# Performance work log

Measured on AMD Instinct MI355X. Metric: run time of the kernel, lower is better.

## Reference

```python
"""Hybrid streaming-encoder trunk: 4 interleaved layers.

Even layers use an S5-style diagonal complex state-space mixer. Odd layers use a
short gated causal convolution mixer. Every layer then applies a 4-head
cross-attention into 256 memory tokens and a squared-ReLU MLP. Each sub-layer is
pre-RMSNorm with a plain residual add, and one final RMSNorm closes the stack.

Inputs:
  x   (BATCH, SEQ, D_MODEL) float32  residual stream
  mem (BATCH, 256, D_MODEL) float32  fixed memory tokens
  plus per-layer parameters, stacked along a leading layer axis.
Output:
  (BATCH, SEQ, D_MODEL)
"""
import math
import jax, jax.numpy as jnp
from jax import lax

D_MODEL = 1024
BATCH = 8
SEQ = 4096
DEPTH = 4

CHUNK = 64
N_MEM = 256
N_MIXERS = 2
SSM_GROUP = 16
SSM_GROUPS = D_MODEL // SSM_GROUP
SSM_STATE = 64
DT_MIN = 1e-3
DT_MAX = 1e-1
CONV_WIDTH = 3
XATTN_HEADS = 4
XATTN_HEAD_DIM = D_MODEL // XATTN_HEADS
MLP_HIDDEN = 4 * D_MODEL
N_SSM_LAYERS = (DEPTH + 1) // 2
N_CONV_LAYERS = DEPTH // 2
NORM_EPS = 1e-6


def _rms_norm(x, g):
    x32 = x.astype(jnp.float32)
    y = x32 * lax.rsqrt(jnp.mean(x32 * x32, axis=-1, keepdims=True) + NORM_EPS)
    return (y * g.astype(jnp.float32)).astype(x.dtype)


def _diag_combine(left, right):
    a1, b1 = left
    a2, b2 = right
    return a1 * a2, a2 * b1 + b2


def _s5_mixer(h, a_re, a_im, log_dt, b_re, b_im, c_re, c_im, d_skip, w_glu):
    """S5 MIMO diagonal ssm per 16-channel group, ZOH discretisation, then GELU + GLU.
    h: (B, S, D). a_*: (G, P). log_dt: (G,). b_*: (G, P, 16). c_*: (G, 16, P)."""
    bsz, seq, dm = h.shape
    n_chunks = seq // CHUNK
    f32 = jnp.float32
    u = h.astype(f32)
    lam = lax.complex(a_re.astype(f32), a_im.astype(f32))
    dt = jnp.exp(log_dt.astype(f32))[:, None]
    a_bar = jnp.exp(lam * dt)
    b = lax.complex(b_re.astype(f32), b_im.astype(f32))
    b_bar = ((a_bar - 1.0) / lam)[:, :, None] * b
    c = lax.complex(c_re.astype(f32), c_im.astype(f32))
    u_chunks = u.reshape(bsz, n_chunks, CHUNK, SSM_GROUPS, SSM_GROUP).transpose(1, 0, 2, 3, 4)
    a_seq = jnp.broadcast_to(a_bar, (CHUNK, bsz, SSM_GROUPS, SSM_STATE))

    def chunk_step(state, u_c):
        bu = jnp.einsum('bcgh,gph->cbgp', u_c.astype(jnp.complex64), b_bar)
        bu = bu.at[0].add(a_bar * state)
        _, states = lax.associative_scan(_diag_combine, (a_seq, bu), axis=0)
        y_c = jnp.einsum('cbgp,ghp->bcgh', states, c).real
        return states[-1], y_c

    state0 = jnp.zeros((bsz, SSM_GROUPS, SSM_STATE), jnp.complex64)
    _, ys = lax.scan(chunk_step, state0, u_chunks)
    y = ys.transpose(1, 0, 2, 3, 4).reshape(bsz, seq, dm) + d_skip.astype(f32) * u
    y = jax.nn.gelu(y).astype(h.dtype)
    val, gate = jnp.split(y @ w_glu, 2, axis=-1)
    return val * jax.nn.sigmoid(gate)


def _short_conv_mixer(h, w_in, conv_w, w_out):
    """y = W_out( B * causal_depthwise_conv3( C * V ) ), where [B | C | V] = h @ w_in."""
    dm = h.shape[-1]
    gate_b, gate_c, v = jnp.split(h @ w_in, 3, axis=-1)
    z = gate_c * v
    z = lax.conv_general_dilated(
        z, conv_w[:, None, :].astype(z.dtype), window_strides=(1,),
        padding=[(CONV_WIDTH - 1, 0)], dimension_numbers=('NWC', 'WIO', 'NWC'),
        feature_group_count=dm)
    return (gate_b * z) @ w_out


def _memory_cross_attention(h, mem_n, w_q, w_kv, w_o):
    bsz, seq, dm = h.shape
    n_mem = mem_n.shape[1]
    q = (h @ w_q).reshape(bsz, seq, XATTN_HEADS, XATTN_HEAD_DIM)
    k, v = jnp.split(mem_n @ w_kv, 2, axis=-1)
    k = k.reshape(bsz, n_mem, XATTN_HEADS, XATTN_HEAD_DIM)
    v = v.reshape(bsz, n_mem, XATTN_HEADS, XATTN_HEAD_DIM)
    s = jnp.einsum('bqhd,bkhd->bhqk', q.astype(jnp.float32), k.astype(jnp.float32)) * (XATTN_HEAD_DIM ** -0.5)
    p = jax.nn.softmax(s, axis=-1)
    o = jnp.einsum('bhqk,bkhd->bqhd', p, v.astype(jnp.float32)).reshape(bsz, seq, dm)
    return o.astype(h.dtype) @ w_o


def _sqrelu_mlp(h, w1, w2):
    a = jax.nn.relu(h @ w1)
    return (a * a) @ w2


def setup_inputs(seed: int = 0) -> dict:
    key = jax.random.key(seed)
    ks = jax.random.split(key, 24)
    f32 = jnp.float32
    D, G, P, H = D_MODEL, SSM_GROUPS, SSM_STATE, SSM_GROUP
    Ls, Lc = N_SSM_LAYERS, N_CONV_LAYERS

    def nrm(k, shape, scale):
        return jax.random.normal(k, shape, f32) * scale

    def gain(k, shape):
        return 1.0 + 0.02 * jax.random.normal(k, shape, f32)

    a_im_base = jnp.pi * jnp.arange(P, dtype=f32)
    return {
        "x": jax.random.normal(ks[0], (BATCH, SEQ, D), f32),
        "mem": jax.random.normal(ks[1], (BATCH, N_MEM, D), f32),
        "mem_norm_g": gain(ks[2], (D,)),
        "mix_norm_g": gain(ks[3], (DEPTH, D)),
        "xattn_norm_g": gain(ks[4], (DEPTH, D)),
        "mlp_norm_g": gain(ks[5], (DEPTH, D)),
        "s5_a_re": -0.5 + 0.01 * jax.random.normal(ks[6], (Ls, G, P), f32),
        "s5_a_im": a_im_base + 0.01 * jax.random.normal(ks[7], (Ls, G, P), f32),
        "s5_log_dt": jax.random.uniform(ks[8], (Ls, G), f32, math.log(DT_MIN), math.log(DT_MAX)),
        "s5_b_re": nrm(ks[9], (Ls, G, P, H), (2.0 * H) ** -0.5),
        "s5_b_im": nrm(ks[10], (Ls, G, P, H), (2.0 * H) ** -0.5),
        "s5_c_re": nrm(ks[11], (Ls, G, H, P), P ** -0.5),
        "s5_c_im": nrm(ks[12], (Ls, G, H, P), P ** -0.5),
        "s5_d": nrm(ks[13], (Ls, D), 1.0),
        "s5_w_glu": nrm(ks[14], (Ls, D, 2 * D), D ** -0.5),
        "conv_w_in": nrm(ks[15], (Lc, D, 3 * D), D ** -0.5),
        "conv_w": nrm(ks[16], (Lc, CONV_WIDTH, D), CONV_WIDTH ** -0.5),
        "conv_w_out": nrm(ks[17], (Lc, D, D), D ** -0.5),
        "xa_w_q": nrm(ks[18], (DEPTH, D, D), D ** -0.5),
        "xa_w_kv": nrm(ks[19], (DEPTH, D, 2 * D), D ** -0.5),
        "xa_w_o": nrm(ks[20], (DEPTH, D, D), D ** -0.5),
        "mlp_w1": nrm(ks[21], (DEPTH, D, MLP_HIDDEN), D ** -0.5),
        "mlp_w2": nrm(ks[22], (DEPTH, MLP_HIDDEN, D), MLP_HIDDEN ** -0.5),
        "final_norm_g": gain(ks[23], (D,)),
    }


def reference(x, mem, mem_norm_g, mix_norm_g, xattn_norm_g, mlp_norm_g,
              s5_a_re, s5_a_im, s5_log_dt, s5_b_re, s5_b_im, s5_c_re, s5_c_im,
              s5_d, s5_w_glu, conv_w_in, conv_w, conv_w_out,
              xa_w_q, xa_w_kv, xa_w_o, mlp_w1, mlp_w2, final_norm_g):
    mem_n = _rms_norm(mem, mem_norm_g)
    for i in range(DEPTH):
        h = _rms_norm(x, mix_norm_g[i])
        j = i // N_MIXERS
        if i % N_MIXERS == 0:
            x = x + _s5_mixer(h, s5_a_re[j], s5_a_im[j], s5_log_dt[j], s5_b_re[j], s5_b_im[j],
                              s5_c_re[j], s5_c_im[j], s5_d[j], s5_w_glu[j])
        else:
            x = x + _short_conv_mixer(h, conv_w_in[j], conv_w[j], conv_w_out[j])
        x = x + _memory_cross_attention(_rms_norm(x, xattn_norm_g[i]), mem_n,
                                        xa_w_q[i], xa_w_kv[i], xa_w_o[i])
        x = x + _sqrelu_mlp(_rms_norm(x, mlp_norm_g[i]), mlp_w1[i], mlp_w2[i])
    return _rms_norm(x, final_norm_g)
```

## Files before the change

### kernel.hip

```cpp
#include <hip/hip_runtime.h>
#include <hip/hip_cooperative_groups.h>
#include <cstdio>
#include <cstdint>
namespace cg = cooperative_groups;

namespace pg8 {
#define PG8_LAS __attribute__((address_space(3)))
typedef unsigned short bf16_t;
typedef short bf16x8 __attribute__((ext_vector_type(8)));
typedef float f32x4 __attribute__((ext_vector_type(4)));
typedef unsigned u32x4 __attribute__((ext_vector_type(4)));
typedef unsigned u32x2 __attribute__((ext_vector_type(2)));
constexpr int BM = 256, BK = 64, HALF = 128, HTB = HALF * BK * 2  , STAGE_BYTES = 8 * HTB, NXCD = 8, WGM = 8;

__host__ __device__ __forceinline__ int lds_byte(int r, int c) { const int st = (r >> 4) * 2 + (c >> 5), rr = r & 15, cc = c & 31, ob = rr * 64 + cc * 2; return st * 1024 + (ob ^ (((ob >> 9) & 1) << 5)); }
__host__ __device__ __forceinline__ void stage_rc(int b, int& R, int& C) { const int st = b / 1024, sb = b % 1024, swz = sb ^ (((sb >> 9) & 1) << 5); R = (st >> 1) * 16 + swz / 64; C = (st & 1) * 32 + (swz % 64) / 2; }
__host__ __device__ __forceinline__ int perm32(int rho) { const int n = rho >> 4, i = rho & 15; return 8 * (i >> 2) + 4 * n + (i & 3); }

struct Unit { int pm, pn; };

struct Order {
    int nM, nN, nwg, G, c; const char* A; const char* B; long am, an, bn, bb, bg;
    __device__ __forceinline__ bool next(int i, Unit& u) const {
        const long L = (long)i * G + c; if (L >= nwg) return false;
        int wgid = (int)L; { const int q = nwg / NXCD, r = nwg % NXCD, xcd = wgid % NXCD, off = wgid / NXCD; wgid = (xcd < r ? xcd * (q + 1) : r * (q + 1) + (xcd - r) * q) + off; }
        const int nig = WGM * nN, gid = wgid / nig, fm = gid * WGM, gsz = (nM - fm) < WGM ? (nM - fm) : WGM;
        u.pm = fm + ((wgid % nig) % gsz); u.pn = (wgid % nig) / gsz; return true;
    }
    __device__ __forceinline__ const char* abase(const Unit& u) const { return A + (long)u.pm * am + (long)u.pn * an; }
    __device__ __forceinline__ const char* bbase(const Unit& u) const { return B + (long)u.pn * bn + (long)(u.pm >> 4) * bb + (long)(u.pm & 63) * bg; }
};

__device__ __forceinline__ unsigned cvt_pk_bf16(float lo, float hi) { unsigned r; asm volatile("v_cvt_pk_bf16_f32 %0, %1, %2" : "=v"(r) : "v"(lo), "v"(hi)); return r; }
__device__ __forceinline__ u32x4 pack8(const f32x4 a, const f32x4 b) { u32x4 w; w.x = cvt_pk_bf16(a[0], a[1]); w.y = cvt_pk_bf16(a[2], a[3]); w.z = cvt_pk_bf16(b[0], b[1]); w.w = cvt_pk_bf16(b[2], b[3]); return w; }
__device__ __forceinline__ float bf_lo(unsigned w) { return __uint_as_float(w << 16); }
__device__ __forceinline__ float bf_hi(unsigned w) { return __uint_as_float(w & 0xffff0000u); }

enum { M_STORE = 0, M_SCALE, M_UP, M_CONVIN, M_RES, M_GLU, M_P, M_O, M_G, M_Y };
__device__ __forceinline__ float gelu_tanh(float y) {
    const float z = 0.7978845608f * (y + 0.044715f * y * y * y);
    const float e = __builtin_amdgcn_exp2f(z * 2.8853900818f);
    const float t = 1.0f - 2.0f * __builtin_amdgcn_rcpf(1.0f + e);
    return 0.5f * y * (1.0f + t);
}
struct Epi {
    static constexpr bool PERM = true;
    int mode, ldc; float mul;
    bf16_t* o0; bf16_t* o1; const float* f0; const float* f1; float* f2; const bf16_t* b0;
    const unsigned long long* sin; unsigned long long* sout;
    __device__ __forceinline__ void operator()(const f32x4 (&acc)[2][2][4][2], const Unit& u, int wr, int wc, int fr, int fq) const {
        const int r0 = u.pm * 256 + wr * 64 + fr;
        const int cw = wc * 32 + 8 * fq;
        if (mode == M_STORE || mode == M_SCALE || mode == M_UP) {
#pragma unroll
            for (int ai = 0; ai < 2; ++ai)
#pragma unroll
                for (int m = 0; m < 4; ++m) { const int row = r0 + ai * 128 + m * 16; float rs = 1.0f;
                    if (mode != M_STORE) rs = __builtin_amdgcn_rsqf((float)sin[row] * (1.0f / (1024.0f * 1048576.0f)) + 1e-6f) * mul;
                    bf16_t* rowp = o0 + (size_t)row * ldc + u.pn * 256 + cw;
#pragma unroll
                    for (int bj = 0; bj < 2; ++bj) { f32x4 v0 = acc[ai][bj][m][0] * rs, v1 = acc[ai][bj][m][1] * rs;
                        if (mode == M_UP) {
#pragma unroll
                            for (int j = 0; j < 4; ++j) { const float a = fmaxf(v0[j], 0.f), b = fmaxf(v1[j], 0.f); v0[j] = a * a; v1[j] = b * b; } }
                        *(u32x4*)(rowp + bj * 128) = pack8(v0, v1); } }
        } else if (mode == M_CONVIN) {
#pragma unroll
            for (int ai = 0; ai < 2; ++ai)
#pragma unroll
                for (int m = 0; m < 4; ++m) { const int row = r0 + ai * 128 + m * 16;
                    const float rs = __builtin_amdgcn_rsqf((float)sin[row] * (1.0f / (1024.0f * 1048576.0f)) + 1e-6f);
                    if (u.pn < 4) { bf16_t* rowp = o0 + (size_t)row * 1024 + u.pn * 256 + cw;
#pragma unroll
                        for (int bj = 0; bj < 2; ++bj) *(u32x4*)(rowp + bj * 128) = pack8(acc[ai][bj][m][0] * rs, acc[ai][bj][m][1] * rs);
                    } else { bf16_t* rowp = o1 + (size_t)row * 1024 + (u.pn - 4) * 128 + cw; const float r2 = rs * rs;
                        *(u32x4*)rowp = pack8(acc[ai][0][m][0] * acc[ai][1][m][0] * r2, acc[ai][0][m][1] * acc[ai][1][m][1] * r2); } }
        } else if (mode == M_RES) {
#pragma unroll
            for (int ai = 0; ai < 2; ++ai)
#pragma unroll
                for (int m = 0; m < 4; ++m) { const int row = r0 + ai * 128 + m * 16; bf16_t* xp = o0 + (size_t)row * 1024 + u.pn * 256 + cw; float ssq = 0.f;
#pragma unroll
                    for (int bj = 0; bj < 2; ++bj) { const u32x4 xw = *(const u32x4*)(xp + bj * 128);
                        f32x4 v0 = acc[ai][bj][m][0], v1 = acc[ai][bj][m][1];
                        v0[0] += bf_lo(xw.x); v0[1] += bf_hi(xw.x); v0[2] += bf_lo(xw.y); v0[3] += bf_hi(xw.y); v1[0] += bf_lo(xw.z); v1[1] += bf_hi(xw.z); v1[2] += bf_lo(xw.w); v1[3] += bf_hi(xw.w);
                        ssq += (v0[0] * v0[0] + v0[1] * v0[1]) + (v0[2] * v0[2] + v0[3] * v0[3]) + (v1[0] * v1[0] + v1[1] * v1[1]) + (v1[2] * v1[2] + v1[3] * v1[3]);
                        *(u32x4*)(xp + bj * 128) = pack8(v0, v1); }
                    if (sout) { ssq += __shfl_xor(ssq, 16); ssq += __shfl_xor(ssq, 32); if (fq == 0) atomicAdd(sout + row, (unsigned long long)(ssq * 1048576.0f + 0.5f)); } }
        } else if (mode == M_GLU) {
#pragma unroll
            for (int ai = 0; ai < 2; ++ai)
#pragma unroll
                for (int m = 0; m < 4; ++m) { const int row = r0 + ai * 128 + m * 16; const size_t off = (size_t)row * 1024 + u.pn * 128 + cw;
                    f32x4 v[2]; float ssq = 0.f;
                    if (f0) { v[0] = *(const f32x4*)(f0 + off); v[1] = *(const f32x4*)(f0 + off + 4); }
                    else { const u32x4 xw = *(const u32x4*)(o0 + off); v[0] = (f32x4){bf_lo(xw.x), bf_hi(xw.x), bf_lo(xw.y), bf_hi(xw.y)}; v[1] = (f32x4){bf_lo(xw.z), bf_hi(xw.z), bf_lo(xw.w), bf_hi(xw.w)}; }
#pragma unroll
                    for (int n = 0; n < 2; ++n) { const f32x4 val = acc[ai][0][m][n], gate = acc[ai][1][m][n];
#pragma unroll
                        for (int j = 0; j < 4; ++j) { const float sg = __builtin_amdgcn_rcpf(1.0f + __builtin_amdgcn_exp2f(-1.4426950409f * gate[j])); v[n][j] += val[j] * sg; ssq += v[n][j] * v[n][j]; } }
                    *(u32x4*)(o0 + off) = pack8(v[0], v[1]);
                    ssq += __shfl_xor(ssq, 16); ssq += __shfl_xor(ssq, 32); if (fq == 0) atomicAdd(sout + row, (unsigned long long)(ssq * 1048576.0f + 0.5f)); }
        } else if (mode == M_P) {
#pragma unroll
            for (int ai = 0; ai < 2; ++ai)
#pragma unroll
                for (int m = 0; m < 4; ++m) { const int row = r0 + ai * 128 + m * 16; bf16_t* rowp = o0 + (size_t)row * 1024 + u.pn * 256 + cw; float s = 0.f;
#pragma unroll
                    for (int bj = 0; bj < 2; ++bj) { f32x4 v0, v1;
#pragma unroll
                        for (int j = 0; j < 4; ++j) { v0[j] = __builtin_amdgcn_exp2f(acc[ai][bj][m][0][j]); v1[j] = __builtin_amdgcn_exp2f(acc[ai][bj][m][1][j]); s += v0[j] + v1[j]; }
                        *(u32x4*)(rowp + bj * 128) = pack8(v0, v1); }
                    s += __shfl_xor(s, 16); s += __shfl_xor(s, 32); if (fq == 0) atomicAdd(sout + (size_t)row * 4 + u.pn, (unsigned long long)(s * 65536.0f + 0.5f)); }
        } else if (mode == M_O) {
#pragma unroll
            for (int ai = 0; ai < 2; ++ai)
#pragma unroll
                for (int m = 0; m < 4; ++m) { const int row = r0 + ai * 128 + m * 16; const float inv = 65536.0f / (float)sin[(size_t)row * 4 + u.pn];
                    bf16_t* rowp = o0 + (size_t)row * 1024 + u.pn * 256 + cw;
#pragma unroll
                    for (int bj = 0; bj < 2; ++bj) *(u32x4*)(rowp + bj * 128) = pack8(acc[ai][bj][m][0] * inv, acc[ai][bj][m][1] * inv); }
        } else if (mode == M_G) {
#pragma unroll
            for (int ai = 0; ai < 2; ++ai)
#pragma unroll
                for (int m = 0; m < 4; ++m) { float* p = f2 + (size_t)(r0 + ai * 128 + m * 16) * 128 + cw;
                    *(f32x4*)p = acc[ai][0][m][0]; *(f32x4*)(p + 4) = acc[ai][0][m][1]; }
        } else {
            const int b = u.pm >> 6, g = u.pm & 63, ho0 = (fq & 1) * 8;
            const f32x4 d0 = *(const f32x4*)(f1 + g * 16 + ho0), d1 = *(const f32x4*)(f1 + g * 16 + ho0 + 4);
#pragma unroll
            for (int ai = 0; ai < 2; ++ai)
#pragma unroll
                for (int m = 0; m < 4; ++m) { const int c = ai * 128 + wr * 64 + m * 16 + fr;
#pragma unroll
                    for (int bj = 0; bj < 2; ++bj) { const int jt = bj * 8 + wc * 2 + (fq >> 1);
                        const u32x4 uw = *(const u32x4*)(b0 + ((size_t)u.pm * 256 + c) * 384 + jt * 16 + ho0);
                        f32x4 v0 = acc[ai][bj][m][0], v1 = acc[ai][bj][m][1];
                        v0[0] += d0[0] * bf_lo(uw.x); v0[1] += d0[1] * bf_hi(uw.x); v0[2] += d0[2] * bf_lo(uw.y); v0[3] += d0[3] * bf_hi(uw.y);
                        v1[0] += d1[0] * bf_lo(uw.z); v1[1] += d1[1] * bf_hi(uw.z); v1[2] += d1[2] * bf_lo(uw.w); v1[3] += d1[3] * bf_hi(uw.w);
#pragma unroll
                        for (int j = 0; j < 4; ++j) { v0[j] = gelu_tanh(v0[j]); v1[j] = gelu_tanh(v1[j]); }
                        *(u32x4*)(o0 + ((size_t)b * 4096 + c * 16 + jt) * 1024 + g * 16 + ho0) = pack8(v0, v1); } }
        }
    }
};

template <class Epi, class Sched, bool ALIGN_EPI = false, bool SP2 = false>
__device__ __forceinline__ void gemm_phase(PG8_LAS unsigned char* lds, const int lda, const int ldb, const int K, const Sched& S, const Epi& E, const int tid) {
    const int wid = __builtin_amdgcn_readfirstlane(tid >> 6), lane = tid & 63, wr = wid >> 2, wc = wid & 3, fr = lane & 15, fq = lane >> 4;
    const int nt = K / BK;
    unsigned voffA[2], voffB[2];
#pragma unroll
    for (int i = 0; i < 2; ++i) { int R, C; stage_rc(tid * 16 + i * 8192, R, C); const int Rb = Epi::PERM ? ((R & ~31) + perm32(R & 31)) : R;
        voffA[i] = (unsigned)(R * lda + C) * 2u; voffB[i] = (unsigned)(Rb * ldb + C) * 2u; }
    const size_t kstep = (size_t)(BK * 2);
    const size_t hstepA = (size_t)HALF * lda * 2, hstepB = (size_t)HALF * ldb * 2;
    const unsigned ldsw = (unsigned)wid * 1024u;
    const int aoff = lds_byte(wr * 64 + fr, fq * 8), boff = lds_byte(wc * 32 + fr, fq * 8);
#define PG8_SA(b, h) (((b) * 2 + (h)) * HTB)
#define PG8_SB(b, h) ((4 + (b) * 2 + (h)) * HTB)
#define PG8_STAGE(bufoff, gbase, voff) do { _Pragma("unroll") for (int _i = 0; _i < 2; ++_i) \
        __builtin_amdgcn_global_load_lds((const unsigned*)((const char*)(gbase) + (voff)[_i]), (PG8_LAS unsigned*)(lds + (bufoff) + ldsw + _i * 8192), 16, 0, 0); } while (0)
#define PG8_LDA(dst, b, h) do { _Pragma("unroll") for (int m = 0; m < 4; ++m) _Pragma("unroll") for (int k = 0; k < 2; ++k) dst[m][k] = *(const PG8_LAS bf16x8*)(lds + PG8_SA(b, h) + aoff + m * 2048 + k * 1024); } while (0)
#define PG8_LDB(dst, b, h) do { _Pragma("unroll") for (int n = 0; n < 2; ++n) _Pragma("unroll") for (int k = 0; k < 2; ++k) dst[n][k] = *(const PG8_LAS bf16x8*)(lds + PG8_SB(b, h) + boff + n * 2048 + k * 1024); } while (0)
#define PG8_MMA(ai, bj, At, Bt) do { __builtin_amdgcn_s_setprio(1); _Pragma("unroll") for (int m = 0; m < 4; ++m) _Pragma("unroll") for (int n = 0; n < 2; ++n) _Pragma("unroll") for (int k = 0; k < 2; ++k) \
        acc[ai][bj][m][n] = __builtin_amdgcn_mfma_f32_16x16x32_bf16(Bt[n][k], At[m][k], acc[ai][bj][m][n], 0, 0, 0); __builtin_amdgcn_s_setprio(0); } while (0)
#define PG8_WAIT_V(n) asm volatile("s_waitcnt vmcnt(" #n ")" ::: "memory")
#define PG8_WAIT_L(n) asm volatile("s_waitcnt lgkmcnt(" #n ")" ::: "memory")
#define PG8_BAR __builtin_amdgcn_s_barrier()
#define PG8_SCHED __builtin_amdgcn_sched_barrier(0)
    Unit cur, nxt; int ui = 0;
    if (!S.next(0, cur)) return;
    f32x4 acc[2][2][4][2];
#pragma unroll
    for (int a = 0; a < 2; ++a)
#pragma unroll
        for (int b = 0; b < 2; ++b)
#pragma unroll
            for (int m = 0; m < 4; ++m)
#pragma unroll
                for (int n = 0; n < 2; ++n) acc[a][b][m][n] = (f32x4){0.f, 0.f, 0.f, 0.f};
    bf16x8 At[4][2], B0[2][2], B1[2][2];
    const char* cA = S.abase(cur); const char* cB = S.bbase(cur);
    if constexpr (SP2) {
        PG8_STAGE(PG8_SB(0, 0), cB, voffB); PG8_STAGE(PG8_SB(0, 1), cB + hstepB, voffB); PG8_STAGE(PG8_SA(0, 0), cA, voffA); PG8_STAGE(PG8_SA(0, 1), cA + hstepA, voffA);
        if (wr == 1) PG8_BAR;
        PG8_WAIT_V(2); PG8_BAR;
        PG8_STAGE(PG8_SB(1, 0), cB + kstep, voffB); PG8_STAGE(PG8_SA(1, 0), cA + kstep, voffA); PG8_STAGE(PG8_SB(1, 1), cB + hstepB + kstep, voffB);
        PG8_WAIT_V(6); PG8_BAR;
    } else {
        PG8_STAGE(PG8_SB(0, 0), cB, voffB); PG8_STAGE(PG8_SA(0, 0), cA, voffA); PG8_STAGE(PG8_SB(0, 1), cB + hstepB, voffB); PG8_STAGE(PG8_SA(0, 1), cA + hstepA, voffA);
        if (wr == 1) PG8_BAR;
        PG8_WAIT_V(4); PG8_BAR;
        PG8_STAGE(PG8_SB(1, 0), cB + kstep, voffB); PG8_STAGE(PG8_SA(1, 0), cA + kstep, voffA); PG8_STAGE(PG8_SB(1, 1), cB + hstepB + kstep, voffB);
        PG8_WAIT_V(6); PG8_BAR;
    }
    for (;;) {
        const bool has_next = S.next(ui + 1, nxt);
        const char* nA = has_next ? S.abase(nxt) : cA; const char* nB = has_next ? S.bbase(nxt) : cB;
        for (int t = 0; t < nt; t += 2) {
            const bool last = (t == nt - 2);
            const char* a1 = cA + (size_t)(t + 1) * kstep;
            const char* a2 = last ? nA : cA + (size_t)(t + 2) * kstep; const char* b2 = last ? nB : cB + (size_t)(t + 2) * kstep;
            const char* a3 = a2 + kstep; const char* b3 = b2 + kstep;
            if constexpr (SP2) {
            PG8_LDB(B0, 0, 0); PG8_LDB(B1, 0, 1); PG8_SCHED; PG8_LDA(At, 0, 0); PG8_STAGE(PG8_SA(1, 1), a1 + hstepA, voffA);
            PG8_WAIT_V(8); PG8_WAIT_L(0); PG8_BAR; PG8_MMA(0, 0, At, B0); PG8_MMA(0, 1, At, B1); PG8_BAR; PG8_SCHED;
            PG8_LDA(At, 0, 1); PG8_STAGE(PG8_SB(0, 0), b2, voffB); PG8_STAGE(PG8_SB(0, 1), b2 + hstepB, voffB); PG8_STAGE(PG8_SA(0, 0), a2, voffA);
            PG8_WAIT_V(8); PG8_WAIT_L(0); PG8_BAR; PG8_MMA(1, 0, At, B0); PG8_MMA(1, 1, At, B1); PG8_BAR; PG8_SCHED;
            PG8_LDB(B0, 1, 0); PG8_LDB(B1, 1, 1); PG8_SCHED; PG8_LDA(At, 1, 0); PG8_STAGE(PG8_SA(0, 1), a2 + hstepA, voffA);
            PG8_WAIT_V(8); PG8_WAIT_L(0); PG8_BAR; PG8_MMA(0, 0, At, B0); PG8_MMA(0, 1, At, B1); PG8_BAR; PG8_SCHED;
            PG8_LDA(At, 1, 1); PG8_STAGE(PG8_SB(1, 0), b3, voffB); PG8_STAGE(PG8_SB(1, 1), b3 + hstepB, voffB); PG8_STAGE(PG8_SA(1, 0), a3, voffA);
            PG8_WAIT_V(8); PG8_WAIT_L(0); PG8_BAR; PG8_MMA(1, 0, At, B0); PG8_MMA(1, 1, At, B1); PG8_BAR; PG8_SCHED;
            } else {
            PG8_LDB(B0, 0, 0); PG8_SCHED; PG8_LDA(At, 0, 0); PG8_STAGE(PG8_SA(1, 1), a1 + hstepA, voffA);
            PG8_WAIT_L(8); PG8_BAR; PG8_WAIT_L(0); PG8_MMA(0, 0, At, B0); PG8_BAR; PG8_SCHED;
            PG8_LDB(B1, 0, 1); PG8_STAGE(PG8_SB(0, 0), b2, voffB);
            PG8_BAR; PG8_WAIT_L(0); PG8_MMA(0, 1, At, B1); PG8_BAR;
            PG8_LDA(At, 0, 1); PG8_STAGE(PG8_SA(0, 0), a2, voffA);
            PG8_BAR; PG8_WAIT_L(0); PG8_MMA(1, 0, At, B0); PG8_BAR; PG8_SCHED;
            PG8_STAGE(PG8_SB(0, 1), b2 + hstepB, voffB);
            PG8_WAIT_V(6); PG8_BAR; PG8_MMA(1, 1, At, B1); PG8_BAR;
            PG8_LDB(B0, 1, 0); PG8_SCHED; PG8_LDA(At, 1, 0); PG8_STAGE(PG8_SA(0, 1), a2 + hstepA, voffA);
            PG8_WAIT_L(8); PG8_BAR; PG8_WAIT_L(0); PG8_MMA(0, 0, At, B0); PG8_BAR; PG8_SCHED;
            PG8_LDB(B1, 1, 1); PG8_STAGE(PG8_SB(1, 0), b3, voffB);
            PG8_BAR; PG8_WAIT_L(0); PG8_MMA(0, 1, At, B1); PG8_BAR;
            PG8_LDA(At, 1, 1); PG8_STAGE(PG8_SA(1, 0), a3, voffA);
            PG8_BAR; PG8_WAIT_L(0); PG8_MMA(1, 0, At, B0); PG8_BAR; PG8_SCHED;
            PG8_STAGE(PG8_SB(1, 1), b3 + hstepB, voffB);
            PG8_WAIT_V(6); PG8_BAR; PG8_MMA(1, 1, At, B1); PG8_BAR;
            }
        }
        if constexpr (ALIGN_EPI) { if (wr == 0) PG8_BAR; }
        { int frv = fr, fqv = fq; asm volatile("" : "+v"(frv), "+v"(fqv)); E(acc, cur, wr, wc, frv, fqv); }
        if (!has_next) break;
#pragma unroll
        for (int a = 0; a < 2; ++a)
#pragma unroll
            for (int b = 0; b < 2; ++b)
#pragma unroll
                for (int m = 0; m < 4; ++m)
#pragma unroll
                    for (int n = 0; n < 2; ++n) acc[a][b][m][n] = (f32x4){0.f, 0.f, 0.f, 0.f};
        cur = nxt; cA = nA; cB = nB; ++ui;
        if constexpr (ALIGN_EPI) { if (wr == 1) PG8_BAR; }
    }
    PG8_WAIT_V(0);
    if constexpr (!ALIGN_EPI) { if (wr == 0) PG8_BAR; }
    PG8_BAR;
#undef PG8_SA
#undef PG8_SB
#undef PG8_STAGE
#undef PG8_LDA
#undef PG8_LDB
#undef PG8_MMA
#undef PG8_WAIT_V
#undef PG8_WAIT_L
#undef PG8_BAR
#undef PG8_SCHED
}
}
using pg8::bf16_t; using pg8::f32x4; using pg8::u32x4; using pg8::u32x2;
#define LAS __attribute__((address_space(3)))

constexpr int BATCH = 8, SEQ = 4096, D = 1024, T = BATCH * SEQ, DEPTH = 4, NMEM = 256, HEADS = 4, HD = 256, FF = 4096;
constexpr int SG = 64, SP = 64, SH = 16, CL = 16, NCH = SEQ / CL;
constexpr int KX = CL * SH + 2 * SP;
constexpr float EPS = 1e-6f;
constexpr int NWAVES = 8, NTHR = 512;
constexpr int LDS_BYTES = 147456;

constexpr size_t MiB = 1u << 20;
constexpr size_t WS_SS = 0;
constexpr size_t WS_L = 4 * MiB;
constexpr size_t WS_ZERO_BYTES = 8 * MiB;
constexpr size_t WS_TAB = 8 * MiB;
constexpr size_t WS_F = 9 * MiB;
constexpr size_t WS_W2X = 14 * MiB;
constexpr size_t WS_MEMN = 26 * MiB;
constexpr size_t WS_KB = 30 * MiB;
constexpr size_t WS_VT = 46 * MiB;
constexpr size_t WS_WGLU = 62 * MiB, WS_WIN = 70 * MiB, WS_WOUT = 82 * MiB, WS_WQ = 86 * MiB, WS_WK = 94 * MiB, WS_WV = 102 * MiB, WS_WO = 110 * MiB, WS_W1 = 118 * MiB, WS_W2 = 150 * MiB;
constexpr size_t WS_XG = 182 * MiB;
constexpr size_t WS_BIG = 246 * MiB;
constexpr size_t WS_BAR = 502 * MiB;
constexpr size_t WS_END = 503 * MiB;
constexpr size_t BG_H = 0, BG_Q = 0, BG_P = 64 * MiB, BG_BC = 0, BG_Z = 64 * MiB, BG_UC = 128 * MiB, BG_UEXT = 0, BG_G = 96 * MiB, BG_Y = 160 * MiB;

struct Args { const float* in[24]; float* out; unsigned char* ws; };

__device__ __forceinline__ float wave_sum(float v) {
#pragma unroll
    for (int o = 1; o < 64; o <<= 1) v += __shfl_xor(v, o);
    return v;
}
__device__ __forceinline__ unsigned f2bf(float f) { unsigned u = __float_as_uint(f); return (u + 0x7fffu + ((u >> 16) & 1u)) >> 16; }
__device__ __forceinline__ unsigned pk2(float lo, float hi) { return f2bf(lo) | (f2bf(hi) << 16); }

__device__ __forceinline__ void transpose_item(const float* W, int K, int N, bf16_t* drow0, int k0, int n0, const float* gain, LAS float* scr, int lane) {
    const float gl = gain ? gain[k0 + lane] : 1.0f;
    float wv[32];
    const float* wp = W + (size_t)(k0 + (lane >> 5)) * N + n0 + (lane & 31);
#pragma unroll
    for (int i = 0; i < 32; ++i) wv[i] = __builtin_nontemporal_load(wp + (size_t)(2 * i) * N);
    asm volatile("" ::: "memory");
#pragma unroll
    for (int i = 0; i < 32; ++i) { const int kk = 2 * i + (lane >> 5); scr[kk * 33 + (lane & 31)] = wv[i] * __shfl(gl, kk); }
    asm volatile("s_waitcnt lgkmcnt(0)" ::: "memory");
    const int c = lane & 7;
#pragma unroll
    for (int j = 0; j < 4; ++j) { const int n = (lane >> 3) + 8 * j; const LAS float* s = scr + (8 * c) * 33 + n;
        u32x4 o; o.x = pk2(s[0 * 33], s[1 * 33]); o.y = pk2(s[2 * 33], s[3 * 33]); o.z = pk2(s[4 * 33], s[5 * 33]); o.w = pk2(s[6 * 33], s[7 * 33]);
        *(u32x4*)(drow0 + (size_t)n * K + k0 + 8 * c) = o; }
    asm volatile("s_waitcnt lgkmcnt(0)" ::: "memory");
}

__device__ __forceinline__ void rms_row(const float* xrow, const float* gain, int lane, f32x4 (&v)[4]) {
    const f32x4* xr = (const f32x4*)xrow + lane; const f32x4* gr = (const f32x4*)gain + lane; float s = 0.f;
#pragma unroll
    for (int j = 0; j < 4; ++j) { v[j] = xr[64 * j]; s += (v[j][0] * v[j][0] + v[j][1] * v[j][1]) + (v[j][2] * v[j][2] + v[j][3] * v[j][3]); }
    const float rstd = 1.0f / sqrtf(wave_sum(s) * (1.0f / D) + EPS);
#pragma unroll
    for (int j = 0; j < 4; ++j) v[j] = v[j] * rstd * gr[64 * j];
}

__device__ __forceinline__ void rms_row_bf(const bf16_t* xrow, const float* gain, int lane, f32x4 (&v)[4]) {
    const u32x2* xr = (const u32x2*)xrow + lane; const f32x4* gr = (const f32x4*)gain + lane; float s = 0.f;
#pragma unroll
    for (int j = 0; j < 4; ++j) { const u32x2 w = xr[64 * j]; v[j] = (f32x4){pg8::bf_lo(w.x), pg8::bf_hi(w.x), pg8::bf_lo(w.y), pg8::bf_hi(w.y)}; s += (v[j][0] * v[j][0] + v[j][1] * v[j][1]) + (v[j][2] * v[j][2] + v[j][3] * v[j][3]); }
    const float rstd = 1.0f / sqrtf(wave_sum(s) * (1.0f / D) + EPS);
#pragma unroll
    for (int j = 0; j < 4; ++j) v[j] = v[j] * rstd * gr[64 * j];
}

template <bool BF> __device__ __forceinline__ void norm_chunk_to_uext(const void* x, const float* gain, bf16_t* uext, int ci, LAS unsigned char* lds, int wave, int lane) {
    const int b = ci >> 8, c = ci & 255; const size_t t0 = (size_t)b * SEQ + c * CL;
    constexpr int PITCH = 2064;
    f32x4 vv[2][4];
#pragma unroll
    for (int r = 0; r < 2; ++r) { const int tok = r * 8 + wave;
        if (BF) { const u32x2* xr = (const u32x2*)((const bf16_t*)x + (t0 + tok) * D) + lane;
#pragma unroll
            for (int j = 0; j < 4; ++j) { const u32x2 w = xr[64 * j]; vv[r][j] = (f32x4){pg8::bf_lo(w.x), pg8::bf_hi(w.x), pg8::bf_lo(w.y), pg8::bf_hi(w.y)}; } }
        else { const f32x4* xr = (const f32x4*)((const float*)x + (t0 + tok) * D) + lane;
#pragma unroll
            for (int j = 0; j < 4; ++j) vv[r][j] = xr[64 * j]; } }
#pragma unroll
    for (int r = 0; r < 2; ++r) { const int tok = r * 8 + wave; float ss = 0.f; const f32x4* gr = (const f32x4*)gain + lane;
#pragma unroll
        for (int j = 0; j < 4; ++j) ss += (vv[r][j][0] * vv[r][j][0] + vv[r][j][1] * vv[r][j][1]) + (vv[r][j][2] * vv[r][j][2] + vv[r][j][3] * vv[r][j][3]);
        const float rstd = 1.0f / sqrtf(wave_sum(ss) * (1.0f / D) + EPS);
#pragma unroll
        for (int j = 0; j < 4; ++j) { const f32x4 v = vv[r][j] * rstd * gr[64 * j]; u32x2 w; w.x = pk2(v[0], v[1]); w.y = pk2(v[2], v[3]); *(LAS u32x2*)(lds + tok * PITCH + (4 * lane + 256 * j) * 2) = w; } }
    __syncthreads();
    const int l32 = lane & 31, tk = l32 >> 1, half = l32 & 1;
#pragma unroll
    for (int gi = 0; gi < 8; gi += 2) { const int g = wave * 8 + gi + (lane >> 5);
        const u32x4 w = *(const LAS u32x4*)(lds + tk * PITCH + (g * 16 + half * 8) * 2);
        *(u32x4*)(uext + ((size_t)(b * 64 + g) * 256 + c) * KX + tk * 16 + half * 8) = w; }
    __syncthreads();
}

struct SsmIn { const float *a_re, *a_im, *log_dt, *b_re, *b_im, *c_re, *c_im; unsigned char* ws; };
__device__ __forceinline__ void build_ssm(const SsmIn& a, int j, int g, LAS unsigned char* lds, int tid) {
    typedef float f32x2 __attribute__((ext_vector_type(2)));
    LAS f32x2* pw = (LAS f32x2*)lds;
    LAS f32x2* bb = (LAS f32x2*)(lds + 8704);
    LAS f32x2* cc = (LAS f32x2*)(lds + 16896);
    LAS float* kk = (LAS float*)(lds + 25088);
    const float* a_re = a.a_re + (size_t)(j * SG + g) * SP; const float* a_im = a.a_im + (size_t)(j * SG + g) * SP;
    const float dt = expf(a.log_dt[j * SG + g]);
    const float* b_re = a.b_re + (size_t)(j * SG + g) * SP * SH; const float* b_im = a.b_im + (size_t)(j * SG + g) * SP * SH;
    const float* c_re = a.c_re + (size_t)(j * SG + g) * SH * SP; const float* c_im = a.c_im + (size_t)(j * SG + g) * SH * SP;
    if (tid < 64) { const float are = a_re[tid], aim = a_im[tid];
        for (int k = 0; k <= 16; ++k) { const float mag = expf(are * dt * (float)k); double ang = (double)aim * (double)dt * (double)k; ang -= 6.283185307179586 * rint(ang * 0.15915494309189535);
            float sn, cs; sincosf((float)ang, &sn, &cs); pw[k * 64 + tid] = (f32x2){mag * cs, mag * sn}; }
        const float mag = expf(are * dt * 1024.0f); double ang = (double)aim * (double)dt * 1024.0; ang -= 6.283185307179586 * rint(ang * 0.15915494309189535);
        float sn, cs; sincosf((float)ang, &sn, &cs);
        f32x4 t; t[0] = pw[16 * 64 + tid].x; t[1] = pw[16 * 64 + tid].y; t[2] = mag * cs; t[3] = mag * sn;
        *(f32x4*)(a.ws + WS_TAB + ((size_t)g * 64 + tid) * 16) = t; }
    __syncthreads();
    for (int idx = tid; idx < 1024; idx += NTHR) { const int p = idx >> 4;
        const float are = a_re[p], aim = a_im[p]; const f32x2 ab = pw[64 + p];
        const float nr = ab.x - 1.0f, ni = ab.y, den = 1.0f / (are * are + aim * aim);
        const float qr = (nr * are + ni * aim) * den, qi = (ni * are - nr * aim) * den;
        const float br = b_re[idx], bi = b_im[idx];
        bb[idx] = (f32x2){qr * br - qi * bi, qr * bi + qi * br};
        cc[idx] = (f32x2){c_re[idx], c_im[idx]}; }
    __syncthreads();
    for (int idx = tid; idx < 4096; idx += NTHR) { const int k = idx >> 8, ho = (idx >> 4) & 15, hi = idx & 15; float s = 0.f;
        for (int p = 0; p < 64; ++p) { const f32x2 c = cc[ho * 64 + p], w = pw[k * 64 + p], bq = bb[p * 16 + hi];
            const float tr = c.x * w.x - c.y * w.y, ti = c.x * w.y + c.y * w.x; s += tr * bq.x - ti * bq.y; }
        kk[idx] = s; }
    __syncthreads();
    unsigned* w2 = (unsigned*)(a.ws + WS_W2X) + (size_t)g * 256 * (KX / 2);
    for (int idx = tid; idx < 256 * (KX / 2); idx += NTHR) { const int n = idx / (KX / 2), kc = (idx % (KX / 2)) * 2, jt = n >> 4, ho = n & 15; float v0, v1;
        if (kc < 256) { const int i = kc >> 4, hi = kc & 15; if (i <= jt) { v0 = kk[((jt - i) * 16 + ho) * 16 + hi]; v1 = kk[((jt - i) * 16 + ho) * 16 + hi + 1]; } else { v0 = 0.f; v1 = 0.f; } }
        else { const int p = (kc - 256) & 63; const f32x2 c0 = cc[ho * 64 + p], c1 = cc[ho * 64 + p + 1], w0 = pw[(jt + 1) * 64 + p], w1 = pw[(jt + 1) * 64 + p + 1];
            if (kc < 320) { v0 = c0.x * w0.x - c0.y * w0.y; v1 = c1.x * w1.x - c1.y * w1.y; } else { v0 = -(c0.x * w0.y + c0.y * w0.x); v1 = -(c1.x * w1.y + c1.y * w1.x); } }
        w2[idx] = pk2(v0, v1); }
    unsigned* fm = (unsigned*)(a.ws + WS_F) + (size_t)g * 128 * 128;
    for (int idx = tid; idx < 128 * 128; idx += NTHR) { const int n = idx >> 7, kc = (idx & 127) * 2, p = n & 63, i = kc >> 4, hi = kc & 15;
        const f32x2 w = pw[(15 - i) * 64 + p], q0 = bb[p * 16 + hi], q1 = bb[p * 16 + hi + 1]; float v0, v1;
        if (n < 64) { v0 = w.x * q0.x - w.y * q0.y; v1 = w.x * q1.x - w.y * q1.y; } else { v0 = w.x * q0.y + w.y * q0.x; v1 = w.x * q1.y + w.y * q1.x; }
        fm[idx] = pk2(v0, v1); }
    __syncthreads();
}

__device__ __forceinline__ void ssm_scan(unsigned char* ws_, LAS unsigned char* lds, const pg8::Order& S, int wave, int lane) {
    struct { unsigned char* ws; } a; a.ws = ws_;
    typedef float f32x2 __attribute__((ext_vector_type(2)));
    LAS f32x2* ex = (LAS f32x2*)lds;
    const float* Gb = (const float*)(a.ws + WS_BIG + BG_G); bf16_t* ue = (bf16_t*)(a.ws + WS_BIG + BG_UEXT);
    for (int i = 0; ; i += 2) {
        pg8::Unit u0, u1; if (!S.next(i, u0)) break; const bool has1 = S.next(i + 1, u1);
        const int bg = (wave >> 2) ? (has1 ? u1.pm : u0.pm) : u0.pm, seg = wave & 3, g = bg & 63, p = lane; const bool live = (wave >> 2) == 0 || has1;
        const f32x4 tb = *(const f32x4*)(a.ws + WS_TAB + ((size_t)g * 64 + p) * 16);
        const float* gp = Gb + ((size_t)bg * 256 + seg * 64) * 128 + p;
        float er = 0.f, ei = 0.f;
        for (int c0 = 0; c0 < 64; c0 += 16) { float gr[16], gi[16];
#pragma unroll
            for (int k = 0; k < 16; ++k) { gr[k] = gp[(size_t)(c0 + k) * 128]; gi[k] = gp[(size_t)(c0 + k) * 128 + 64]; }
#pragma unroll
            for (int k = 0; k < 16; ++k) { const float nr = tb[0] * er - tb[1] * ei + gr[k], ni = tb[0] * ei + tb[1] * er + gi[k]; er = nr; ei = ni; } }
        ex[wave * 64 + p] = (f32x2){er, ei};
        __syncthreads();
        float sr = 0.f, si = 0.f;
        for (int s = 0; s < seg; ++s) { const f32x2 e = ex[((wave & 4) + s) * 64 + p]; const float nr = tb[2] * sr - tb[3] * si + e.x, ni = tb[2] * si + tb[3] * sr + e.y; sr = nr; si = ni; }
        bf16_t* up = ue + ((size_t)bg * 256 + seg * 64) * KX + 256 + p;
        for (int c0 = 0; c0 < 64; c0 += 16) { float gr[16], gi[16];
#pragma unroll
            for (int k = 0; k < 16; ++k) { gr[k] = gp[(size_t)(c0 + k) * 128]; gi[k] = gp[(size_t)(c0 + k) * 128 + 64]; }
#pragma unroll
            for (int k = 0; k < 16; ++k) { if (live) { up[(size_t)(c0 + k) * KX] = (bf16_t)f2bf(sr); up[(size_t)(c0 + k) * KX + 64] = (bf16_t)f2bf(si); }
                const float nr = tb[0] * sr - tb[1] * si + gr[k], ni = tb[0] * si + tb[1] * sr + gi[k]; sr = nr; si = ni; } }
        __syncthreads();
    }
}

#define XB_TMO      128
#define XB_XCNT(j)  (256  + 64 * (j))
#define XB_XSUB(j)  (1280 + 64 * (j))
#define XB_XGEN(j)  (2304 + 64 * (j))
#define XB_TOP      3328
#define XB_TOPGEN   3392
#define XCD_BAR_WORDS 3456
#define XB_SPIN_CAP (1u << 22)
__device__ __forceinline__ unsigned xb_ld(unsigned* p)              { return __hip_atomic_load(p, __ATOMIC_RELAXED, __HIP_MEMORY_SCOPE_AGENT); }
__device__ __forceinline__ unsigned xb_add(unsigned* p, unsigned v) { return __hip_atomic_fetch_add(p, v, __ATOMIC_RELAXED, __HIP_MEMORY_SCOPE_AGENT); }
__device__ __forceinline__ unsigned xb_xcc_id() { return (unsigned)__builtin_amdgcn_s_getreg((3 << 11) | 20) & 0xFu; }
#define XB_SPIN(cond, bar) do { unsigned _sp = 0; while (cond) { __builtin_amdgcn_s_sleep(1); \
    if ((++_sp & 255u) == 0u) { if (xb_ld(&(bar)[XB_TMO])) break; if (_sp > XB_SPIN_CAP) { atomicAdd(&(bar)[XB_TMO], 1u); break; } } } } while (0)
struct XcdBarrier { unsigned* bar; unsigned x; volatile LAS unsigned* st; };
__device__ __forceinline__ XcdBarrier xcd_barrier_post(unsigned* bar, volatile LAS unsigned* st) {
    XcdBarrier b; b.bar = bar; b.x = xb_xcc_id(); b.st = st;
    if (threadIdx.x == 0) (void)xb_add(&bar[XB_XCNT(b.x)], 1u);
    return b;
}
__device__ __forceinline__ void xcd_barrier_complete(unsigned* bar, unsigned x, unsigned& nloc, unsigned& nx) {
    const unsigned G = gridDim.x * gridDim.y * gridDim.z;
    unsigned sum, cnt, mine, sp = 0u;
    for (;;) {
        sum = 0u; cnt = 0u; mine = 0u;
#pragma unroll
        for (unsigned j = 0; j < 16; ++j) { const unsigned c = xb_ld(&bar[XB_XCNT(j)]); sum += c; cnt += (c > 0u) ? 1u : 0u; mine = (j == x) ? c : mine; }
        if (sum == G) break;
        __builtin_amdgcn_s_sleep(1);
        if ((++sp & 255u) == 0u) { if (xb_ld(&bar[XB_TMO])) break; if (sp > XB_SPIN_CAP) { atomicAdd(&bar[XB_TMO], 1u); break; } }
    }
    nloc = mine > 0u ? mine : 1u; nx = cnt > 0u ? cnt : 1u;
}
__device__ __forceinline__ void xcd_barrier(const XcdBarrier& b) {
    asm volatile("s_waitcnt vmcnt(0)" ::: "memory");
    __syncthreads();
    if (threadIdx.x == 0) {
        unsigned* bar = b.bar;
        __builtin_amdgcn_s_waitcnt(0);
        unsigned nloc = b.st[0], nx = b.st[1];
        if (nloc == 0u) { xcd_barrier_complete(bar, b.x, nloc, nx); b.st[0] = nloc; b.st[1] = nx; }
        const unsigned old = xb_add(&bar[XB_XSUB(b.x)], 1u);
        const unsigned gen = old / nloc;
        if (old + 1u == (gen + 1u) * nloc) {
            __builtin_amdgcn_fence(__ATOMIC_RELEASE, "agent");
            asm volatile("s_waitcnt vmcnt(0)" ::: "memory");
            const unsigned og = xb_add(&bar[XB_TOP], 1u);
            const unsigned tg = og / nx;
            if (og + 1u == (tg + 1u) * nx) xb_add(&bar[XB_TOPGEN], 1u);
            else XB_SPIN(xb_ld(&bar[XB_TOPGEN]) == tg, bar);
            __builtin_amdgcn_fence(__ATOMIC_ACQUIRE, "agent");
            xb_add(&bar[XB_XGEN(b.x)], 1u);
            asm volatile("s_waitcnt vmcnt(0)" ::: "memory");
        } else {
            XB_SPIN(xb_ld(&bar[XB_XGEN(b.x)]) == gen, bar);
            __builtin_amdgcn_fence(__ATOMIC_ACQUIRE, "agent");
            asm volatile("s_waitcnt vmcnt(0)" ::: "memory");
        }
    }
    __syncthreads();
}

enum { PH_P0 = 0, PH_KVK, PH_KVV, PH_SSM1, PH_SCAN, PH_SSM3, PH_GLU, PH_Q, PH_SP, PH_OV, PH_WO, PH_UP, PH_DOWN, PH_CONVIN, PH_CONV, PH_CONVOUT, PH_NORM2, PH_FINAL };
constexpr int NPROG = 43;
#ifndef PROBE_REP_MASK
#define PROBE_REP_MASK 0u
#endif
#ifndef PROBE_P0_PARTS
#define PROBE_P0_PARTS 0u
#endif
#ifndef PROBE_SYNC_REP
#define PROBE_SYNC_REP 1
#endif

__global__ void __launch_bounds__(NTHR, 2) mega_fwd(Args a) {
    extern __shared__ __attribute__((aligned(16))) unsigned char lds_raw[];
    cg::grid_group grid = cg::this_grid();
    LAS unsigned char* lds = (LAS unsigned char*)lds_raw;
    const int Gn = gridDim.x, bx = blockIdx.x, wave0 = __builtin_amdgcn_readfirstlane((int)(threadIdx.x >> 6));
    const int vcu = (Gn % 8 == 0) ? (bx % 8) * (Gn / 8) + bx / 8 : bx;
    const int NGW = Gn * NWAVES;
#define AS4 __attribute__((address_space(4)))
    { unsigned char* ws = a.ws;
    if (threadIdx.x < 8) ((LAS unsigned*)(lds + 131072 + 64))[threadIdx.x] = 0u;
    __syncthreads();
    (void)xcd_barrier_post((unsigned*)(ws + WS_BAR), (volatile LAS unsigned*)(lds + 131072 + 64)); }

#pragma nounroll
    for (int pi = 0; pi < NPROG; ++pi) {
        int ph, l = 0;
        if (pi < 3) ph = pi;
        else { int q = pi - 3;
            if (q == 19) ph = PH_NORM2; else if (q == 39) ph = PH_FINAL;
            else { if (q >= 20) { q -= 20; l = 2; } int r = q; if (q >= 10) { r = q - 10; l += 1; }
                if (l & 1) ph = (r < 3) ? PH_CONVIN + r : PH_Q + (r - 3); else ph = (r < 4) ? PH_SSM1 + r : PH_Q + (r - 4); } }
        const int j = l >> 1;
        const AS4 char* kp = (const AS4 char*)__builtin_amdgcn_kernarg_segment_ptr(); asm volatile("" : "+s"(kp));
#define INP(k) (*(const float* const AS4*)(kp + 8 * (k)))
        unsigned char* const ws = *(unsigned char* const AS4*)(kp + 200);
        float* const xres = *(float* const AS4*)(kp + 192);
        bf16_t* const XG = (bf16_t*)(ws + WS_XG);
        unsigned char* const big = ws + WS_BIG;
        int lanev = (int)__builtin_amdgcn_mbcnt_hi(~0u, __builtin_amdgcn_mbcnt_lo(~0u, 0u)); asm volatile("" : "+v"(lanev));
        const int lane = lanev, wave = wave0, tid = wave * 64 + lane, gw = vcu * NWAVES + wave;
        bool is_gemm = true, do_sync = true, local_seam = false;
        pg8::Order S; pg8::Epi E; int lda = D, ldb = D, K = D;
        S.G = Gn; S.c = bx; S.an = 0; S.bb = 0; S.bg = 0; S.nM = T / 256; S.nN = 4; S.A = nullptr; S.B = nullptr; S.am = 256L * D * 2; S.bn = 256L * D * 2;
        E.mode = pg8::M_STORE; E.ldc = D; E.mul = 1.0f; E.o0 = nullptr; E.o1 = nullptr; E.f0 = nullptr; E.f1 = nullptr; E.f2 = nullptr; E.b0 = nullptr; E.sin = nullptr; E.sout = nullptr;
        unsigned long long* const SSb = (unsigned long long*)(ws + WS_SS); unsigned long long* const Lb = (unsigned long long*)(ws + WS_L) + (size_t)l * T * 4;
        const int nrep_ng = ((PROBE_REP_MASK >> ph) & 1u) ? 2 : 1;
#pragma nounroll
        for (int rpn = 0; rpn < nrep_ng; ++rpn)
        switch (ph) {
        case PH_P0: { is_gemm = false;
            { f32x4* z = (f32x4*)ws; const f32x4 zero = {0.f, 0.f, 0.f, 0.f}; for (int i = bx * NTHR + tid; i < (int)(WS_ZERO_BYTES / 16); i += Gn * NTHR) z[i] = zero; }
            LAS float* scr = (LAS float*)(lds + wave * 8448);
#pragma nounroll
            for (int rq = 0; rq < ((PROBE_P0_PARTS & 1u) ? 2 : 1); ++rq)
            for (int it = gw; it < 30720; it += NGW) {
                int r = it, idx, K_ = 1024, N_ = 1024, typ; const float* src; const float* gain = nullptr;
                if (r < 2048) { idx = r >> 10; r &= 1023; src = INP(14) + (size_t)idx * 1024 * 2048; N_ = 2048; typ = 0; }
                else if ((r -= 2048) < 3072) { idx = r / 1536; r %= 1536; src = INP(15) + (size_t)idx * 1024 * 3072; N_ = 3072; typ = 1; gain = INP(3) + (size_t)(2 * idx + 1) * D; }
                else if ((r -= 3072) < 1024) { idx = r >> 9; r &= 511; src = INP(17) + (size_t)idx * 1024 * 1024; typ = 2; }
                else if ((r -= 1024) < 2048) { idx = r >> 9; r &= 511; src = INP(18) + (size_t)idx * 1024 * 1024; typ = 3; gain = INP(4) + (size_t)idx * D; }
                else if ((r -= 2048) < 4096) { idx = r >> 10; r &= 1023; src = INP(19) + (size_t)idx * 1024 * 2048; N_ = 2048; typ = 4; }
                else if ((r -= 4096) < 2048) { idx = r >> 9; r &= 511; src = INP(20) + (size_t)idx * 1024 * 1024; typ = 5; }
                else if ((r -= 2048) < 8192) { idx = r >> 11; r &= 2047; src = INP(21) + (size_t)idx * 1024 * 4096; N_ = 4096; typ = 6; gain = INP(5) + (size_t)idx * D; }
                else { r -= 8192; idx = r >> 11; r &= 2047; src = INP(22) + (size_t)idx * 4096 * 1024; K_ = 4096; typ = 7; }
                const int nblk = N_ / 32, kb = r / nblk, nb = r % nblk, k0 = 64 * kb, n0 = 32 * nb; bf16_t* dst;
                switch (typ) {
                case 0: { const int n1 = n0 & 1023, row = (n1 >> 7) * 256 + (n0 >= 1024 ? 128 : 0) + (n1 & 127); dst = (bf16_t*)(ws + WS_WGLU) + ((size_t)idx * 2048 + row) * 1024; } break;
                case 1: { int row; if (n0 < 1024) row = n0; else { const int n1 = (n0 - 1024) & 1023; row = 1024 + (n1 >> 7) * 256 + (n0 >= 2048 ? 128 : 0) + (n1 & 127); } dst = (bf16_t*)(ws + WS_WIN) + ((size_t)idx * 3072 + row) * 1024; } break;
                case 2: dst = (bf16_t*)(ws + WS_WOUT) + ((size_t)idx * 1024 + n0) * 1024; break;
                case 3: dst = (bf16_t*)(ws + WS_WQ) + ((size_t)idx * 1024 + n0) * 1024; break;
                case 4: dst = (n0 < 1024) ? (bf16_t*)(ws + WS_WK) + ((size_t)idx * 1024 + n0) * 1024 : (bf16_t*)(ws + WS_WV) + ((size_t)idx * 1024 + n0 - 1024) * 1024; break;
                case 5: dst = (bf16_t*)(ws + WS_WO) + ((size_t)idx * 1024 + n0) * 1024; break;
                case 6: dst = (bf16_t*)(ws + WS_W1) + ((size_t)idx * 4096 + n0) * 1024; break;
                default: dst = (bf16_t*)(ws + WS_W2) + ((size_t)idx * 1024 + n0) * 4096; break;
                }
                transpose_item(src, K_, N_, dst, k0, n0, gain, scr, lane);
            }
            for (int m = gw; m < BATCH * NMEM; m += NGW) { f32x4 v[4]; rms_row(INP(1) + (size_t)m * D, INP(2), lane, v); u32x2* o = (u32x2*)((bf16_t*)(ws + WS_MEMN) + (size_t)m * D) + lane;
#pragma unroll
                for (int jj = 0; jj < 4; ++jj) { u32x2 w; w.x = pk2(v[jj][0], v[jj][1]); w.y = pk2(v[jj][2], v[jj][3]); o[64 * jj] = w; } }
            __syncthreads();
#pragma nounroll
            for (int rq = 0; rq < ((PROBE_P0_PARTS & 2u) ? 2 : 1); ++rq)
            for (int ci = bx; ci < BATCH * NCH; ci += Gn) norm_chunk_to_uext<false>(INP(0), INP(3), (bf16_t*)(big + BG_UEXT), ci, lds, wave, lane);
            { SsmIn si{INP(6), INP(7), INP(8), INP(9), INP(10), INP(11), INP(12), ws}; for (int rq = 0; rq < ((PROBE_P0_PARTS & 4u) ? 2 : 1); ++rq) for (int g = bx; g < SG; g += Gn) build_ssm(si, 0, g, lds, tid); }
        } break;
        case PH_KVK: S.nM = BATCH * NMEM / 256; S.nN = 16; S.A = (const char*)(ws + WS_MEMN); S.B = (const char*)(ws + WS_WK); E.o0 = (bf16_t*)(ws + WS_KB); E.ldc = 4096; do_sync = false; break;
        case PH_KVV: S.nM = 16; S.nN = BATCH * NMEM / 256; S.A = (const char*)(ws + WS_WV); S.B = (const char*)(ws + WS_MEMN); E.o0 = (bf16_t*)(ws + WS_VT); E.ldc = 2048; S.c = (bx + Gn / 2) % Gn; do_sync = false; break;
        case PH_SSM1: S.nM = BATCH * SG; S.nN = 1; S.A = (const char*)(big + BG_UEXT); S.am = 256L * KX * 2; S.B = (const char*)(ws + WS_F); S.bn = 0; S.bg = 128L * 256 * 2; lda = KX; ldb = 256; K = 256;
            E.mode = pg8::M_G; E.f2 = (float*)(big + BG_G); local_seam = true; break;
        case PH_SCAN: is_gemm = false; local_seam = true; S.nM = BATCH * SG; S.nN = 1; S.nwg = S.nM; ssm_scan(ws, lds, S, wave, lane); break;
        case PH_SSM3: S.nM = BATCH * SG; S.nN = 1; S.A = (const char*)(big + BG_UEXT); S.am = 256L * KX * 2; S.B = (const char*)(ws + WS_W2X); S.bn = 0; S.bg = 256L * KX * 2; lda = KX; ldb = KX; K = KX;
            E.mode = pg8::M_Y; E.o0 = (bf16_t*)(big + BG_Y); E.b0 = (const bf16_t*)(big + BG_UEXT); E.f1 = INP(13) + (size_t)j * D; break;
        case PH_GLU: S.nN = 8; S.A = (const char*)(big + BG_Y); S.B = (const char*)(ws + WS_WGLU + (size_t)j * 2048 * 1024 * 2);
            E.mode = pg8::M_GLU; E.f0 = (l == 0) ? INP(0) : nullptr; E.o0 = XG; E.sout = SSb + (size_t)(l * 3 + 1) * T; break;
        case PH_Q: S.A = (const char*)XG; S.B = (const char*)(ws + WS_WQ + (size_t)l * 1024 * 1024 * 2);
            E.mode = pg8::M_SCALE; E.o0 = (bf16_t*)(big + BG_Q); E.sin = SSb + (size_t)(l * 3 + 1) * T; E.mul = 0.0625f * 1.4426950409f; local_seam = true; break;
        case PH_SP: S.A = (const char*)(big + BG_Q); S.an = 256 * 2; S.B = (const char*)(ws + WS_KB + (size_t)l * 1024 * 2); S.bn = 256 * 2; S.bb = 256L * 4096 * 2; ldb = 4096; K = 256;
            E.mode = pg8::M_P; E.o0 = (bf16_t*)(big + BG_P); E.sout = Lb; local_seam = true; break;
        case PH_OV: S.A = (const char*)(big + BG_P); S.an = 256 * 2; S.B = (const char*)(ws + WS_VT + (size_t)l * 1024 * 2048 * 2); S.bn = 256L * 2048 * 2; S.bb = 256 * 2; ldb = 2048; K = 256;
            E.mode = pg8::M_O; E.o0 = (bf16_t*)(big + BG_Q); E.sin = Lb; break;
        case PH_WO: S.A = (const char*)(big + BG_Q); S.B = (const char*)(ws + WS_WO + (size_t)l * 1024 * 1024 * 2);
            E.mode = pg8::M_RES; E.o0 = XG; E.sout = SSb + (size_t)(l * 3 + 2) * T; break;
        case PH_UP: S.nN = 16; S.A = (const char*)XG; S.B = (const char*)(ws + WS_W1 + (size_t)l * 4096 * 1024 * 2);
            E.mode = pg8::M_UP; E.o0 = (bf16_t*)(big + BG_H); E.ldc = FF; E.sin = SSb + (size_t)(l * 3 + 2) * T; break;
        case PH_DOWN: S.A = (const char*)(big + BG_H); S.am = 256L * FF * 2; S.B = (const char*)(ws + WS_W2 + (size_t)l * 4096 * 1024 * 2); S.bn = 256L * FF * 2; lda = FF; ldb = FF; K = FF;
            E.mode = pg8::M_RES; E.o0 = XG;
            if ((l & 1) == 0) E.sout = SSb + (size_t)((l + 1) * 3) * T; break;
        case PH_CONVIN: S.nN = 12; S.A = (const char*)XG; S.B = (const char*)(ws + WS_WIN + (size_t)j * 3072 * 1024 * 2);
            E.mode = pg8::M_CONVIN; E.o0 = (bf16_t*)(big + BG_BC); E.o1 = (bf16_t*)(big + BG_Z); E.sin = SSb + (size_t)(l * 3) * T; break;
        case PH_CONV: { is_gemm = false;
            const bf16_t* Bc = (const bf16_t*)(big + BG_BC); const bf16_t* Z = (const bf16_t*)(big + BG_Z); bf16_t* Uc = (bf16_t*)(big + BG_UC); const float* cw = INP(16) + (size_t)j * 3 * D;
            for (int i = bx * NTHR + tid; i < T * 128; i += Gn * NTHR) { const int t = i >> 7, c8 = (i & 127) * 8, tl = t & (SEQ - 1); const size_t off = (size_t)t * D + c8;
                const u32x4 z0 = *(const u32x4*)(Z + off), bv = *(const u32x4*)(Bc + off); u32x4 z1 = {0u, 0u, 0u, 0u}, z2 = {0u, 0u, 0u, 0u};
                if (tl >= 1) z1 = *(const u32x4*)(Z + off - D); if (tl >= 2) z2 = *(const u32x4*)(Z + off - 2 * D);
                f32x4 o0, o1;
#pragma unroll
                for (int q = 0; q < 4; ++q) { const int cc = c8 + 2 * q;
                    const float w0a = cw[cc], w0b = cw[cc + 1], w1a = cw[D + cc], w1b = cw[D + cc + 1], w2a = cw[2 * D + cc], w2b = cw[2 * D + cc + 1];
                    const float ra = pg8::bf_lo(bv[q]) * (w0a * pg8::bf_lo(z2[q]) + w1a * pg8::bf_lo(z1[q]) + w2a * pg8::bf_lo(z0[q]));
                    const float rb = pg8::bf_hi(bv[q]) * (w0b * pg8::bf_hi(z2[q]) + w1b * pg8::bf_hi(z1[q]) + w2b * pg8::bf_hi(z0[q]));
                    if (q < 2) { o0[2 * q] = ra; o0[2 * q + 1] = rb; } else { o1[2 * (q - 2)] = ra; o1[2 * (q - 2) + 1] = rb; } }
                *(u32x4*)(Uc + off) = pg8::pack8(o0, o1); }
        } break;
        case PH_CONVOUT: S.A = (const char*)(big + BG_UC); S.B = (const char*)(ws + WS_WOUT + (size_t)j * 1024 * 1024 * 2);
            E.mode = pg8::M_RES; E.o0 = XG; E.sout = SSb + (size_t)(l * 3 + 1) * T; break;
        case PH_NORM2: is_gemm = false;
            for (int ci = bx; ci < BATCH * NCH; ci += Gn) norm_chunk_to_uext<true>(XG, INP(3) + 2 * D, (bf16_t*)(big + BG_UEXT), ci, lds, wave, lane);
            { SsmIn si{INP(6), INP(7), INP(8), INP(9), INP(10), INP(11), INP(12), ws}; for (int g = bx; g < SG; g += Gn) build_ssm(si, 1, g, lds, tid); }
            break;
        default: is_gemm = false;
            for (int m = gw; m < T; m += NGW) { f32x4 v[4]; rms_row_bf(XG + (size_t)m * D, INP(23), lane, v); f32x4* o = (f32x4*)(xres + (size_t)m * D) + lane;
#pragma unroll
                for (int jj = 0; jj < 4; ++jj) o[64 * jj] = v[jj]; }
            do_sync = false; break;
        }
        S.nwg = S.nM * S.nN;
        if (is_gemm) { const int nrep = ((PROBE_REP_MASK >> ph) & 1u) ? 2 : 1;
#pragma nounroll
            for (int rp = 0; rp < nrep; ++rp) pg8::gemm_phase<pg8::Epi, pg8::Order, true, true>(lds, lda, ldb, K, S, E, tid); }
        if (do_sync) {
            if (local_seam) {
                asm volatile("s_waitcnt vmcnt(0)" ::: "memory"); __builtin_amdgcn_fence(__ATOMIC_ACQUIRE, "agent"); asm volatile("s_waitcnt vmcnt(0)" ::: "memory"); __syncthreads();
            } else if (pi == 0) {
                __builtin_amdgcn_fence(__ATOMIC_RELEASE, "agent"); asm volatile("s_waitcnt vmcnt(0)" ::: "memory");
#pragma nounroll
                for (int sr = 0; sr < PROBE_SYNC_REP; ++sr) grid.sync();
                __builtin_amdgcn_fence(__ATOMIC_ACQUIRE, "agent"); asm volatile("s_waitcnt vmcnt(0)" ::: "memory");
            } else {
#pragma nounroll
                for (int sr = 0; sr < PROBE_SYNC_REP; ++sr) { unsigned* barp = (unsigned*)(ws + WS_BAR); XcdBarrier xb; xb.bar = barp; xb.x = xb_xcc_id(); xb.st = (volatile LAS unsigned*)(lds + 131072 + 64); xcd_barrier(xb); }
            }
        }
    }
}

extern "C" void kernel_launch(void* const* d_in, const int* in_sizes, int n_in, void* d_out, int out_size, void* d_ws, size_t ws_size, hipStream_t stream) {
    static int grid = 0;
    if (grid == 0) {
        if (n_in != 24 || out_size != T * D || ws_size < WS_END) { fprintf(stderr, "kernel_launch: unexpected shapes (n_in %d out %d ws %zu)\n", n_in, out_size, ws_size); grid = -1; return; }
        int dev = 0, cus = 0, per_cu = 0;
        (void)hipGetDevice(&dev); (void)hipDeviceGetAttribute(&cus, hipDeviceAttributeMultiprocessorCount, dev);
        if (hipFuncSetAttribute((const void*)mega_fwd, hipFuncAttributeMaxDynamicSharedMemorySize, LDS_BYTES) != hipSuccess) { fprintf(stderr, "kernel_launch: hipFuncSetAttribute failed\n"); grid = -1; return; }
        if (hipOccupancyMaxActiveBlocksPerMultiprocessor(&per_cu, (const void*)mega_fwd, NTHR, LDS_BYTES) != hipSuccess || per_cu < 1) { (void)hipGetLastError(); per_cu = 1; }
        grid = cus * per_cu;
        fprintf(stderr, "kernel_launch: %d CUs x %d blocks/CU\n", cus, per_cu);
    }
    if (grid < 0) return;
    if (hipMemsetAsync((char*)d_ws + WS_BAR, 0, XCD_BAR_WORDS * 4, stream) != hipSuccess) { fprintf(stderr, "kernel_launch: memset failed\n"); return; }
    Args a{};
    for (int i = 0; i < 24; ++i) a.in[i] = (const float*)d_in[i];
    a.out = (float*)d_out; a.ws = (unsigned char*)d_ws;
    void* kargs[] = {&a};
    hipError_t e = hipLaunchCooperativeKernel((const void*)mega_fwd, dim3(grid), dim3(NTHR), kargs, LDS_BYTES, stream);
    if (e != hipSuccess) fprintf(stderr, "kernel_launch: cooperative launch failed: %s (grid %d)\n", hipGetErrorString(e), grid);
}
```

Before: 4.620 ms.

## Restructure memory cross-attention by folding Wq/Wo into per-batch K and V matrices

Cross-attention now precomputes per-layer, per-batch products of the memory keys with Wq and of Wo with the memory values. Scores then come from one GEMM of the residual stream against the folded key matrix, with a single-pass softmax epilogue that reduces row sums through LDS. The output projection becomes one GEMM against the folded value matrix. This drops the separate Q projection, the atomic row-sum buffer and the O-rescale pass, and the KVV phase is removed. Several epilogues also batch their global loads ahead of compute, and some grid syncs are dropped. The risks are bf16 rounding of the folded weights and correctness of the removed syncs.

```diff
diff --git a/kernel.hip b/kernel.hip
--- a/kernel.hip
+++ b/kernel.hip
@@ -20,15 +20,15 @@
 struct Unit { int pm, pn; };
 
 struct Order {
-    int nM, nN, nwg, G, c; const char* A; const char* B; long am, an, bn, bb, bg;
+    int nM, nN, nwg, G, c, ash, amask, bsh, bmask; const char* A; const char* B; long am, am2, an, bn, bb, bg;
     __device__ __forceinline__ bool next(int i, Unit& u) const {
         const long L = (long)i * G + c; if (L >= nwg) return false;
         int wgid = (int)L; { const int q = nwg / NXCD, r = nwg % NXCD, xcd = wgid % NXCD, off = wgid / NXCD; wgid = (xcd < r ? xcd * (q + 1) : r * (q + 1) + (xcd - r) * q) + off; }
         const int nig = WGM * nN, gid = wgid / nig, fm = gid * WGM, gsz = (nM - fm) < WGM ? (nM - fm) : WGM;
         u.pm = fm + ((wgid % nig) % gsz); u.pn = (wgid % nig) / gsz; return true;
     }
-    __device__ __forceinline__ const char* abase(const Unit& u) const { return A + (long)u.pm * am + (long)u.pn * an; }
-    __device__ __forceinline__ const char* bbase(const Unit& u) const { return B + (long)u.pn * bn + (long)(u.pm >> 4) * bb + (long)(u.pm & 63) * bg; }
+    __device__ __forceinline__ const char* abase(const Unit& u) const { return A + (long)(u.pm >> ash) * am + (long)(u.pm & amask) * am2 + (long)u.pn * an; }
+    __device__ __forceinline__ const char* bbase(const Unit& u) const { return B + (long)u.pn * bn + (long)(u.pm >> bsh) * bb + (long)(u.pm & bmask) * bg; }
 };
 
 __device__ __forceinline__ unsigned cvt_pk_bf16(float lo, float hi) { unsigned r; asm volatile("v_cvt_pk_bf16_f32 %0, %1, %2" : "=v"(r) : "v"(lo), "v"(hi)); return r; }
@@ -36,7 +36,7 @@
 __device__ __forceinline__ float bf_lo(unsigned w) { return __uint_as_float(w << 16); }
 __device__ __forceinline__ float bf_hi(unsigned w) { return __uint_as_float(w & 0xffff0000u); }
 
-enum { M_STORE = 0, M_SCALE, M_UP, M_CONVIN, M_RES, M_GLU, M_P, M_O, M_G, M_Y };
+enum { M_STORE = 0, M_SCALE, M_UP, M_CONVIN, M_RES, M_GLU, M_SOFT, M_STORE_N, M_G, M_Y };
 __device__ __forceinline__ float gelu_tanh(float y) {
     const float z = 0.7978845608f * (y + 0.044715f * y * y * y);
     const float e = __builtin_amdgcn_exp2f(z * 2.8853900818f);
@@ -48,78 +48,119 @@
     int mode, ldc; float mul;
     bf16_t* o0; bf16_t* o1; const float* f0; const float* f1; float* f2; const bf16_t* b0;
     const unsigned long long* sin; unsigned long long* sout;
-    __device__ __forceinline__ void operator()(const f32x4 (&acc)[2][2][4][2], const Unit& u, int wr, int wc, int fr, int fq) const {
+    __device__ __forceinline__ void operator()(f32x4 (&acc)[2][2][4][2], const Unit& u, int wr, int wc, int fr, int fq, PG8_LAS unsigned char* xlds) const {
         const int r0 = u.pm * 256 + wr * 64 + fr;
         const int cw = wc * 32 + 8 * fq;
         if (mode == M_STORE || mode == M_SCALE || mode == M_UP) {
+            float rs[8];
+            if (mode != M_STORE) { unsigned long long sv[8];
+#pragma unroll
+                for (int i = 0; i < 8; ++i) sv[i] = sin[r0 + (i >> 2) * 128 + (i & 3) * 16];
+#pragma unroll
+                for (int i = 0; i < 8; ++i) rs[i] = __builtin_amdgcn_rsqf((float)sv[i] * (1.0f / (1024.0f * 1048576.0f)) + 1e-6f) * mul;
+            } else {
+#pragma unroll
+                for (int i = 0; i < 8; ++i) rs[i] = 1.0f; }
 #pragma unroll
             for (int ai = 0; ai < 2; ++ai)
 #pragma unroll
-                for (int m = 0; m < 4; ++m) { const int row = r0 + ai * 128 + m * 16; float rs = 1.0f;
-                    if (mode != M_STORE) rs = __builtin_amdgcn_rsqf((float)sin[row] * (1.0f / (1024.0f * 1048576.0f)) + 1e-6f) * mul;
+                for (int m = 0; m < 4; ++m) { const int row = r0 + ai * 128 + m * 16; const float r_ = rs[ai * 4 + m];
                     bf16_t* rowp = o0 + (size_t)row * ldc + u.pn * 256 + cw;
 #pragma unroll
-                    for (int bj = 0; bj < 2; ++bj) { f32x4 v0 = acc[ai][bj][m][0] * rs, v1 = acc[ai][bj][m][1] * rs;
+                    for (int bj = 0; bj < 2; ++bj) { f32x4 v0 = acc[ai][bj][m][0] * r_, v1 = acc[ai][bj][m][1] * r_;
                         if (mode == M_UP) {
 #pragma unroll
                             for (int j = 0; j < 4; ++j) { const float a = fmaxf(v0[j], 0.f), b = fmaxf(v1[j], 0.f); v0[j] = a * a; v1[j] = b * b; } }
                         *(u32x4*)(rowp + bj * 128) = pack8(v0, v1); } }
         } else if (mode == M_CONVIN) {
+            float rs[8]; { unsigned long long sv[8];
+#pragma unroll
+                for (int i = 0; i < 8; ++i) sv[i] = sin[r0 + (i >> 2) * 128 + (i & 3) * 16];
+#pragma unroll
+                for (int i = 0; i < 8; ++i) rs[i] = __builtin_amdgcn_rsqf((float)sv[i] * (1.0f / (1024.0f * 1048576.0f)) + 1e-6f); }
 #pragma unroll
             for (int ai = 0; ai < 2; ++ai)
 #pragma unroll
-                for (int m = 0; m < 4; ++m) { const int row = r0 + ai * 128 + m * 16;
-                    const float rs = __builtin_amdgcn_rsqf((float)sin[row] * (1.0f / (1024.0f * 1048576.0f)) + 1e-6f);
+                for (int m = 0; m < 4; ++m) { const int row = r0 + ai * 128 + m * 16; const float r_ = rs[ai * 4 + m];
                     if (u.pn < 4) { bf16_t* rowp = o0 + (size_t)row * 1024 + u.pn * 256 + cw;
 #pragma unroll
-                        for (int bj = 0; bj < 2; ++bj) *(u32x4*)(rowp + bj * 128) = pack8(acc[ai][bj][m][0] * rs, acc[ai][bj][m][1] * rs);
-                    } else { bf16_t* rowp = o1 + (size_t)row * 1024 + (u.pn - 4) * 128 + cw; const float r2 = rs * rs;
+                        for (int bj = 0; bj < 2; ++bj) *(u32x4*)(rowp + bj * 128) = pack8(acc[ai][bj][m][0] * r_, acc[ai][bj][m][1] * r_);
+                    } else { bf16_t* rowp = o1 + (size_t)row * 1024 + (u.pn - 4) * 128 + cw; const float r2 = r_ * r_;
                         *(u32x4*)rowp = pack8(acc[ai][0][m][0] * acc[ai][1][m][0] * r2, acc[ai][0][m][1] * acc[ai][1][m][1] * r2); } }
         } else if (mode == M_RES) {
+            bf16_t* const xb = o0 + (size_t)r0 * 1024 + u.pn * 256 + cw;
+#pragma unroll
+            for (int ai = 0; ai < 2; ++ai) { u32x4 xw[4][2];
+#pragma unroll
+                for (int m = 0; m < 4; ++m)
+#pragma unroll
+                    for (int bj = 0; bj < 2; ++bj) xw[m][bj] = *(const u32x4*)(xb + (size_t)(ai * 128 + m * 16) * 1024 + bj * 128);
+                asm volatile("" ::: "memory");
+#pragma unroll
+                for (int m = 0; m < 4; ++m) { float ssq = 0.f;
+#pragma unroll
+                    for (int bj = 0; bj < 2; ++bj) { const u32x4 w = xw[m][bj];
+                        f32x4 v0 = acc[ai][bj][m][0], v1 = acc[ai][bj][m][1];
+                        v0[0] += bf_lo(w.x); v0[1] += bf_hi(w.x); v0[2] += bf_lo(w.y); v0[3] += bf_hi(w.y); v1[0] += bf_lo(w.z); v1[1] += bf_hi(w.z); v1[2] += bf_lo(w.w); v1[3] += bf_hi(w.w);
+                        ssq += (v0[0] * v0[0] + v0[1] * v0[1]) + (v0[2] * v0[2] + v0[3] * v0[3]) + (v1[0] * v1[0] + v1[1] * v1[1]) + (v1[2] * v1[2] + v1[3] * v1[3]);
+                        *(u32x4*)(xb + (size_t)(ai * 128 + m * 16) * 1024 + bj * 128) = pack8(v0, v1); }
+                    if (sout) { ssq += __shfl_xor(ssq, 16); ssq += __shfl_xor(ssq, 32); if (fq == 0) atomicAdd(sout + r0 + ai * 128 + m * 16, (unsigned long long)(ssq * 1048576.0f + 0.5f)); } } }
+        } else if (mode == M_GLU) {
+            const size_t off0 = (size_t)r0 * 1024 + u.pn * 128 + cw;
+#pragma unroll
+            for (int ai = 0; ai < 2; ++ai) { f32x4 xv[4][2];
+                if (f0) {
+#pragma unroll
+                    for (int m = 0; m < 4; ++m) { xv[m][0] = *(const f32x4*)(f0 + off0 + (size_t)(ai * 128 + m * 16) * 1024); xv[m][1] = *(const f32x4*)(f0 + off0 + (size_t)(ai * 128 + m * 16) * 1024 + 4); }
+                } else { u32x4 xw[4];
+#pragma unroll
+                    for (int m = 0; m < 4; ++m) xw[m] = *(const u32x4*)(o0 + off0 + (size_t)(ai * 128 + m * 16) * 1024);
+#pragma unroll
+                    for (int m = 0; m < 4; ++m) { xv[m][0] = (f32x4){bf_lo(xw[m].x), bf_hi(xw[m].x), bf_lo(xw[m].y), bf_hi(xw[m].y)}; xv[m][1] = (f32x4){bf_lo(xw[m].z), bf_hi(xw[m].z), bf_lo(xw[m].w), bf_hi(xw[m].w)}; } }
+                asm volatile("" ::: "memory");
+#pragma unroll
+                for (int m = 0; m < 4; ++m) { f32x4 v[2]; float ssq = 0.f; v[0] = xv[m][0]; v[1] = xv[m][1];
+#pragma unroll
+                    for (int n = 0; n < 2; ++n) { const f32x4 val = acc[ai][0][m][n], gate = acc[ai][1][m][n];
+#pragma unroll
+                        for (int j = 0; j < 4; ++j) { const float sg = __builtin_amdgcn_rcpf(1.0f + __builtin_amdgcn_exp2f(-1.4426950409f * gate[j])); v[n][j] += val[j] * sg; ssq += v[n][j] * v[n][j]; } }
+                    *(u32x4*)(o0 + off0 + (size_t)(ai * 128 + m * 16) * 1024) = pack8(v[0], v[1]);
+                    ssq += __shfl_xor(ssq, 16); ssq += __shfl_xor(ssq, 32); if (fq == 0) atomicAdd(sout + r0 + ai * 128 + m * 16, (unsigned long long)(ssq * 1048576.0f + 0.5f)); } }
+        } else if (mode == M_SOFT) {
+            PG8_LAS float* PS = (PG8_LAS float*)xlds + (wr * 64 + fr) * 4;
+            const unsigned long long* sp = sin + r0;
 #pragma unroll
             for (int ai = 0; ai < 2; ++ai)
 #pragma unroll
-                for (int m = 0; m < 4; ++m) { const int row = r0 + ai * 128 + m * 16; bf16_t* xp = o0 + (size_t)row * 1024 + u.pn * 256 + cw; float ssq = 0.f;
-#pragma unroll
-                    for (int bj = 0; bj < 2; ++bj) { const u32x4 xw = *(const u32x4*)(xp + bj * 128);
-                        f32x4 v0 = acc[ai][bj][m][0], v1 = acc[ai][bj][m][1];
-                        v0[0] += bf_lo(xw.x); v0[1] += bf_hi(xw.x); v0[2] += bf_lo(xw.y); v0[3] += bf_hi(xw.y); v1[0] += bf_lo(xw.z); v1[1] += bf_hi(xw.z); v1[2] += bf_lo(xw.w); v1[3] += bf_hi(xw.w);
-                        ssq += (v0[0] * v0[0] + v0[1] * v0[1]) + (v0[2] * v0[2] + v0[3] * v0[3]) + (v1[0] * v1[0] + v1[1] * v1[1]) + (v1[2] * v1[2] + v1[3] * v1[3]);
-                        *(u32x4*)(xp + bj * 128) = pack8(v0, v1); }
-                    if (sout) { ssq += __shfl_xor(ssq, 16); ssq += __shfl_xor(ssq, 32); if (fq == 0) atomicAdd(sout + row, (unsigned long long)(ssq * 1048576.0f + 0.5f)); } }
-        } else if (mode == M_GLU) {
+                for (int m = 0; m < 4; ++m) { float sm = 0.f; const float r_ = __builtin_amdgcn_rsqf((float)sp[ai * 128 + m * 16] * (1.0f / (1024.0f * 1048576.0f)) + 1e-6f) * mul;
+#pragma unroll
+                    for (int bj = 0; bj < 2; ++bj)
+#pragma unroll
+                        for (int n = 0; n < 2; ++n)
+#pragma unroll
+                            for (int j = 0; j < 4; ++j) sm += __builtin_amdgcn_exp2f(acc[ai][bj][m][n][j] * r_);
+                    sm += __shfl_xor(sm, 16); sm += __shfl_xor(sm, 32);
+                    if (fq == 0) PS[(ai * 128 + m * 16) * 4 + wc] = sm; }
+            asm volatile("s_waitcnt lgkmcnt(0)" ::: "memory"); __builtin_amdgcn_s_barrier(); asm volatile("" ::: "memory");
 #pragma unroll
             for (int ai = 0; ai < 2; ++ai)
 #pragma unroll
-                for (int m = 0; m < 4; ++m) { const int row = r0 + ai * 128 + m * 16; const size_t off = (size_t)row * 1024 + u.pn * 128 + cw;
-                    f32x4 v[2]; float ssq = 0.f;
-                    if (f0) { v[0] = *(const f32x4*)(f0 + off); v[1] = *(const f32x4*)(f0 + off + 4); }
-                    else { const u32x4 xw = *(const u32x4*)(o0 + off); v[0] = (f32x4){bf_lo(xw.x), bf_hi(xw.x), bf_lo(xw.y), bf_hi(xw.y)}; v[1] = (f32x4){bf_lo(xw.z), bf_hi(xw.z), bf_lo(xw.w), bf_hi(xw.w)}; }
-#pragma unroll
-                    for (int n = 0; n < 2; ++n) { const f32x4 val = acc[ai][0][m][n], gate = acc[ai][1][m][n];
-#pragma unroll
-                        for (int j = 0; j < 4; ++j) { const float sg = __builtin_amdgcn_rcpf(1.0f + __builtin_amdgcn_exp2f(-1.4426950409f * gate[j])); v[n][j] += val[j] * sg; ssq += v[n][j] * v[n][j]; } }
-                    *(u32x4*)(o0 + off) = pack8(v[0], v[1]);
-                    ssq += __shfl_xor(ssq, 16); ssq += __shfl_xor(ssq, 32); if (fq == 0) atomicAdd(sout + row, (unsigned long long)(ssq * 1048576.0f + 0.5f)); }
-        } else if (mode == M_P) {
+                for (int m = 0; m < 4; ++m) { const f32x4 ps = *(const PG8_LAS f32x4*)(PS + (ai * 128 + m * 16) * 4);
+                    const float r_ = __builtin_amdgcn_rsqf((float)sp[ai * 128 + m * 16] * (1.0f / (1024.0f * 1048576.0f)) + 1e-6f) * mul;
+                    const float inv = 1.0f / ((ps[0] + ps[1]) + (ps[2] + ps[3]));
+                    bf16_t* rowp = o0 + (size_t)(r0 + ai * 128 + m * 16) * 1024 + u.pn * 256 + cw;
+#pragma unroll
+                    for (int bj = 0; bj < 2; ++bj) { f32x4 v0, v1;
+#pragma unroll
+                        for (int j = 0; j < 4; ++j) { v0[j] = __builtin_amdgcn_exp2f(acc[ai][bj][m][0][j] * r_) * inv; v1[j] = __builtin_amdgcn_exp2f(acc[ai][bj][m][1][j] * r_) * inv; }
+                        *(u32x4*)(rowp + bj * 128) = pack8(v0, v1); } }
+        } else if (mode == M_STORE_N) {
 #pragma unroll
             for (int ai = 0; ai < 2; ++ai)
 #pragma unroll
-                for (int m = 0; m < 4; ++m) { const int row = r0 + ai * 128 + m * 16; bf16_t* rowp = o0 + (size_t)row * 1024 + u.pn * 256 + cw; float s = 0.f;
-#pragma unroll
-                    for (int bj = 0; bj < 2; ++bj) { f32x4 v0, v1;
-#pragma unroll
-                        for (int j = 0; j < 4; ++j) { v0[j] = __builtin_amdgcn_exp2f(acc[ai][bj][m][0][j]); v1[j] = __builtin_amdgcn_exp2f(acc[ai][bj][m][1][j]); s += v0[j] + v1[j]; }
-                        *(u32x4*)(rowp + bj * 128) = pack8(v0, v1); }
-                    s += __shfl_xor(s, 16); s += __shfl_xor(s, 32); if (fq == 0) atomicAdd(sout + (size_t)row * 4 + u.pn, (unsigned long long)(s * 65536.0f + 0.5f)); }
-        } else if (mode == M_O) {
-#pragma unroll
-            for (int ai = 0; ai < 2; ++ai)
-#pragma unroll
-                for (int m = 0; m < 4; ++m) { const int row = r0 + ai * 128 + m * 16; const float inv = 65536.0f / (float)sin[(size_t)row * 4 + u.pn];
-                    bf16_t* rowp = o0 + (size_t)row * 1024 + u.pn * 256 + cw;
-#pragma unroll
-                    for (int bj = 0; bj < 2; ++bj) *(u32x4*)(rowp + bj * 128) = pack8(acc[ai][bj][m][0] * inv, acc[ai][bj][m][1] * inv); }
+                for (int m = 0; m < 4; ++m) { bf16_t* rowp = o0 + ((size_t)(u.pm >> 2) * 1024 + u.pn * 256 + ai * 128 + wr * 64 + m * 16 + fr) * 1024 + (u.pm & 3) * 256 + cw;
+#pragma unroll
+                    for (int bj = 0; bj < 2; ++bj) *(u32x4*)(rowp + bj * 128) = pack8(acc[ai][bj][m][0], acc[ai][bj][m][1]); }
         } else if (mode == M_G) {
 #pragma unroll
             for (int ai = 0; ai < 2; ++ai)
@@ -129,19 +170,25 @@
         } else {
             const int b = u.pm >> 6, g = u.pm & 63, ho0 = (fq & 1) * 8;
             const f32x4 d0 = *(const f32x4*)(f1 + g * 16 + ho0), d1 = *(const f32x4*)(f1 + g * 16 + ho0 + 4);
-#pragma unroll
-            for (int ai = 0; ai < 2; ++ai)
-#pragma unroll
-                for (int m = 0; m < 4; ++m) { const int c = ai * 128 + wr * 64 + m * 16 + fr;
-#pragma unroll
-                    for (int bj = 0; bj < 2; ++bj) { const int jt = bj * 8 + wc * 2 + (fq >> 1);
-                        const u32x4 uw = *(const u32x4*)(b0 + ((size_t)u.pm * 256 + c) * 384 + jt * 16 + ho0);
+            const bf16_t* const ub = b0 + ((size_t)u.pm * 256 + wr * 64 + fr) * 384 + (wc * 2 + (fq >> 1)) * 16 + ho0;
+            bf16_t* const yb = o0 + ((size_t)b * 4096 + (wr * 64 + fr) * 16 + wc * 2 + (fq >> 1)) * 1024 + g * 16 + ho0;
+#pragma unroll
+            for (int ai = 0; ai < 2; ++ai) { u32x4 uw[4][2];
+#pragma unroll
+                for (int m = 0; m < 4; ++m)
+#pragma unroll
+                    for (int bj = 0; bj < 2; ++bj) uw[m][bj] = *(const u32x4*)(ub + (size_t)(ai * 128 + m * 16) * 384 + bj * 128);
+                asm volatile("" ::: "memory");
+#pragma unroll
+                for (int m = 0; m < 4; ++m)
+#pragma unroll
+                    for (int bj = 0; bj < 2; ++bj) { const u32x4 w = uw[m][bj];
                         f32x4 v0 = acc[ai][bj][m][0], v1 = acc[ai][bj][m][1];
-                        v0[0] += d0[0] * bf_lo(uw.x); v0[1] += d0[1] * bf_hi(uw.x); v0[2] += d0[2] * bf_lo(uw.y); v0[3] += d0[3] * bf_hi(uw.y);
-                        v1[0] += d1[0] * bf_lo(uw.z); v1[1] += d1[1] * bf_hi(uw.z); v1[2] += d1[2] * bf_lo(uw.w); v1[3] += d1[3] * bf_hi(uw.w);
+                        v0[0] += d0[0] * bf_lo(w.x); v0[1] += d0[1] * bf_hi(w.x); v0[2] += d0[2] * bf_lo(w.y); v0[3] += d0[3] * bf_hi(w.y);
+                        v1[0] += d1[0] * bf_lo(w.z); v1[1] += d1[1] * bf_hi(w.z); v1[2] += d1[2] * bf_lo(w.w); v1[3] += d1[3] * bf_hi(w.w);
 #pragma unroll
                         for (int j = 0; j < 4; ++j) { v0[j] = gelu_tanh(v0[j]); v1[j] = gelu_tanh(v1[j]); }
-                        *(u32x4*)(o0 + ((size_t)b * 4096 + c * 16 + jt) * 1024 + g * 16 + ho0) = pack8(v0, v1); } }
+                        *(u32x4*)(yb + (size_t)(ai * 128 + m * 16) * 16384 + bj * 8192) = pack8(v0, v1); } }
         }
     }
 };
@@ -233,7 +280,7 @@
             }
         }
         if constexpr (ALIGN_EPI) { if (wr == 0) PG8_BAR; }
-        { int frv = fr, fqv = fq; asm volatile("" : "+v"(frv), "+v"(fqv)); E(acc, cur, wr, wc, frv, fqv); }
+        { int frv = fr, fqv = fq; asm volatile("" : "+v"(frv), "+v"(fqv)); E(acc, cur, wr, wc, frv, fqv, lds + 131072 + 1024); }
         if (!has_next) break;
 #pragma unroll
         for (int a = 0; a < 2; ++a)
@@ -286,7 +333,7 @@
 constexpr size_t WS_BIG = 246 * MiB;
 constexpr size_t WS_BAR = 502 * MiB;
 constexpr size_t WS_END = 503 * MiB;
-constexpr size_t BG_H = 0, BG_Q = 0, BG_P = 64 * MiB, BG_BC = 0, BG_Z = 64 * MiB, BG_UC = 128 * MiB, BG_UEXT = 0, BG_G = 96 * MiB, BG_Y = 160 * MiB;
+constexpr size_t BG_H = 0, BG_P = 0, BG_MB = 64 * MiB, BG_NB = 80 * MiB, BG_BC = 0, BG_Z = 64 * MiB, BG_UC = 128 * MiB, BG_UEXT = 0, BG_G = 96 * MiB, BG_Y = 160 * MiB;
 
 struct Args { const float* in[24]; float* out; unsigned char* ws; };
 
@@ -500,7 +547,7 @@
     __syncthreads();
 }
 
-enum { PH_P0 = 0, PH_KVK, PH_KVV, PH_SSM1, PH_SCAN, PH_SSM3, PH_GLU, PH_Q, PH_SP, PH_OV, PH_WO, PH_UP, PH_DOWN, PH_CONVIN, PH_CONV, PH_CONVOUT, PH_NORM2, PH_FINAL };
+enum { PH_P0 = 0, PH_KVK, PH_KVV, PH_SSM1, PH_SCAN, PH_SSM3, PH_GLU, PH_Q  , PH_SP  , PH_OV  , PH_WO  , PH_UP, PH_DOWN, PH_CONVIN, PH_CONV, PH_CONVOUT, PH_NORM2, PH_FINAL };
 constexpr int NPROG = 43;
 #ifndef PROBE_REP_MASK
 #define PROBE_REP_MASK 0u
@@ -544,7 +591,7 @@
         const int lane = lanev, wave = wave0, tid = wave * 64 + lane, gw = vcu * NWAVES + wave;
         bool is_gemm = true, do_sync = true, local_seam = false;
         pg8::Order S; pg8::Epi E; int lda = D, ldb = D, K = D;
-        S.G = Gn; S.c = bx; S.an = 0; S.bb = 0; S.bg = 0; S.nM = T / 256; S.nN = 4; S.A = nullptr; S.B = nullptr; S.am = 256L * D * 2; S.bn = 256L * D * 2;
+        S.G = Gn; S.c = bx; S.an = 0; S.bb = 0; S.bg = 0; S.ash = 0; S.amask = 0; S.am2 = 0; S.bsh = 4; S.bmask = 63; S.nM = T / 256; S.nN = 4; S.A = nullptr; S.B = nullptr; S.am = 256L * D * 2; S.bn = 256L * D * 2;
         E.mode = pg8::M_STORE; E.ldc = D; E.mul = 1.0f; E.o0 = nullptr; E.o1 = nullptr; E.f0 = nullptr; E.f1 = nullptr; E.f2 = nullptr; E.b0 = nullptr; E.sin = nullptr; E.sout = nullptr;
         unsigned long long* const SSb = (unsigned long long*)(ws + WS_SS); unsigned long long* const Lb = (unsigned long long*)(ws + WS_L) + (size_t)l * T * 4;
         const int nrep_ng = ((PROBE_REP_MASK >> ph) & 1u) ? 2 : 1;
@@ -552,7 +599,7 @@
         for (int rpn = 0; rpn < nrep_ng; ++rpn)
         switch (ph) {
         case PH_P0: { is_gemm = false;
-            { f32x4* z = (f32x4*)ws; const f32x4 zero = {0.f, 0.f, 0.f, 0.f}; for (int i = bx * NTHR + tid; i < (int)(WS_ZERO_BYTES / 16); i += Gn * NTHR) z[i] = zero; }
+            { f32x4* z = (f32x4*)ws; float zf = 0.f; asm volatile("" : "+v"(zf)); const f32x4 zero = {zf, zf, zf, zf}; for (int i = bx * NTHR + tid; i < (int)(WS_ZERO_BYTES / 16); i += Gn * NTHR) z[i] = zero; }
             LAS float* scr = (LAS float*)(lds + wave * 8448);
 #pragma nounroll
             for (int rq = 0; rq < ((PROBE_P0_PARTS & 1u) ? 2 : 1); ++rq)
@@ -577,6 +624,15 @@
                 case 6: dst = (bf16_t*)(ws + WS_W1) + ((size_t)idx * 4096 + n0) * 1024; break;
                 default: dst = (bf16_t*)(ws + WS_W2) + ((size_t)idx * 1024 + n0) * 4096; break;
                 }
+                if (typ == 3) {
+                    const f32x4* sp = (const f32x4*)(src + (size_t)r * 2048) + lane; u32x2* dp = (u32x2*)((bf16_t*)(ws + WS_WQ) + (size_t)idx * 1024 * 1024 + (size_t)r * 2048) + lane;
+                    f32x4 wv[8];
+#pragma unroll
+                    for (int q = 0; q < 8; ++q) wv[q] = __builtin_nontemporal_load(sp + 64 * q);
+                    const float g0 = gain[2 * r], g1 = gain[2 * r + 1];
+#pragma unroll
+                    for (int q = 0; q < 8; ++q) { const float gq = q < 4 ? g0 : g1; u32x2 w; w.x = pk2(wv[q][0] * gq, wv[q][1] * gq); w.y = pk2(wv[q][2] * gq, wv[q][3] * gq); dp[64 * q] = w; }
+                    continue; }
                 transpose_item(src, K_, N_, dst, k0, n0, gain, scr, lane);
             }
             for (int m = gw; m < BATCH * NMEM; m += NGW) { f32x4 v[4]; rms_row(INP(1) + (size_t)m * D, INP(2), lane, v); u32x2* o = (u32x2*)((bf16_t*)(ws + WS_MEMN) + (size_t)m * D) + lane;
@@ -588,22 +644,28 @@
             for (int ci = bx; ci < BATCH * NCH; ci += Gn) norm_chunk_to_uext<false>(INP(0), INP(3), (bf16_t*)(big + BG_UEXT), ci, lds, wave, lane);
             { SsmIn si{INP(6), INP(7), INP(8), INP(9), INP(10), INP(11), INP(12), ws}; for (int rq = 0; rq < ((PROBE_P0_PARTS & 4u) ? 2 : 1); ++rq) for (int g = bx; g < SG; g += Gn) build_ssm(si, 0, g, lds, tid); }
         } break;
-        case PH_KVK: S.nM = BATCH * NMEM / 256; S.nN = 16; S.A = (const char*)(ws + WS_MEMN); S.B = (const char*)(ws + WS_WK); E.o0 = (bf16_t*)(ws + WS_KB); E.ldc = 4096; do_sync = false; break;
-        case PH_KVV: S.nM = 16; S.nN = BATCH * NMEM / 256; S.A = (const char*)(ws + WS_WV); S.B = (const char*)(ws + WS_MEMN); E.o0 = (bf16_t*)(ws + WS_VT); E.ldc = 2048; S.c = (bx + Gn / 2) % Gn; do_sync = false; break;
+        case PH_KVK: S.nM = BATCH * NMEM / 256; S.nN = 32; S.A = (const char*)(ws + WS_MEMN); S.B = (const char*)(ws + WS_WK); E.o0 = (bf16_t*)(ws + WS_KB); E.ldc = 8192; do_sync = false; break;
+        case PH_KVV: is_gemm = false; do_sync = false; break;
         case PH_SSM1: S.nM = BATCH * SG; S.nN = 1; S.A = (const char*)(big + BG_UEXT); S.am = 256L * KX * 2; S.B = (const char*)(ws + WS_F); S.bn = 0; S.bg = 128L * 256 * 2; lda = KX; ldb = 256; K = 256;
             E.mode = pg8::M_G; E.f2 = (float*)(big + BG_G); local_seam = true; break;
         case PH_SCAN: is_gemm = false; local_seam = true; S.nM = BATCH * SG; S.nN = 1; S.nwg = S.nM; ssm_scan(ws, lds, S, wave, lane); break;
         case PH_SSM3: S.nM = BATCH * SG; S.nN = 1; S.A = (const char*)(big + BG_UEXT); S.am = 256L * KX * 2; S.B = (const char*)(ws + WS_W2X); S.bn = 0; S.bg = 256L * KX * 2; lda = KX; ldb = KX; K = KX;
             E.mode = pg8::M_Y; E.o0 = (bf16_t*)(big + BG_Y); E.b0 = (const bf16_t*)(big + BG_UEXT); E.f1 = INP(13) + (size_t)j * D; break;
         case PH_GLU: S.nN = 8; S.A = (const char*)(big + BG_Y); S.B = (const char*)(ws + WS_WGLU + (size_t)j * 2048 * 1024 * 2);
-            E.mode = pg8::M_GLU; E.f0 = (l == 0) ? INP(0) : nullptr; E.o0 = XG; E.sout = SSb + (size_t)(l * 3 + 1) * T; break;
-        case PH_Q: S.A = (const char*)XG; S.B = (const char*)(ws + WS_WQ + (size_t)l * 1024 * 1024 * 2);
-            E.mode = pg8::M_SCALE; E.o0 = (bf16_t*)(big + BG_Q); E.sin = SSb + (size_t)(l * 3 + 1) * T; E.mul = 0.0625f * 1.4426950409f; local_seam = true; break;
-        case PH_SP: S.A = (const char*)(big + BG_Q); S.an = 256 * 2; S.B = (const char*)(ws + WS_KB + (size_t)l * 1024 * 2); S.bn = 256 * 2; S.bb = 256L * 4096 * 2; ldb = 4096; K = 256;
-            E.mode = pg8::M_P; E.o0 = (bf16_t*)(big + BG_P); E.sout = Lb; local_seam = true; break;
-        case PH_OV: S.A = (const char*)(big + BG_P); S.an = 256 * 2; S.B = (const char*)(ws + WS_VT + (size_t)l * 1024 * 2048 * 2); S.bn = 256L * 2048 * 2; S.bb = 256 * 2; ldb = 2048; K = 256;
-            E.mode = pg8::M_O; E.o0 = (bf16_t*)(big + BG_Q); E.sin = Lb; break;
-        case PH_WO: S.A = (const char*)(big + BG_Q); S.B = (const char*)(ws + WS_WO + (size_t)l * 1024 * 1024 * 2);
+            E.mode = pg8::M_GLU; E.f0 = (l == 0) ? INP(0) : nullptr; E.o0 = XG; E.sout = SSb + (size_t)(l * 3 + 1) * T; do_sync = false; break;
+        case PH_Q:
+            S.nM = 32; S.nN = 4; S.A = (const char*)(ws + WS_KB + (size_t)l * 1024 * 2); S.ash = 2; S.am = 256L * 8192 * 2; S.amask = 3; S.am2 = 256 * 2;
+            S.B = (const char*)(ws + WS_WQ + (size_t)l * 1024 * 1024 * 2); S.bn = 256L * 1024 * 2; S.bmask = 3; S.bg = 256 * 2; lda = 8192; ldb = 1024; K = 256;
+            E.o0 = (bf16_t*)(big + BG_MB); E.ldc = 1024; do_sync = false; break;
+        case PH_SP:
+            S.nM = 32; S.nN = 4; S.c = (bx + Gn / 2) % Gn; S.A = (const char*)(ws + WS_WO + (size_t)l * 1024 * 1024 * 2); S.am = 0; S.amask = 3; S.am2 = 256 * 2; S.an = 256L * 1024 * 2;
+            S.B = (const char*)(ws + WS_KB + (size_t)(4096 + l * 1024) * 2); S.bn = 0; S.bsh = 2; S.bb = 256L * 8192 * 2; S.bmask = 3; S.bg = 256 * 2; lda = 1024; ldb = 8192; K = 256;
+            E.mode = pg8::M_STORE_N; E.o0 = (bf16_t*)(big + BG_NB); break;
+        case PH_OV:
+            S.A = (const char*)XG; S.B = (const char*)(big + BG_MB); S.bb = 1024L * 1024 * 2;
+            E.mode = pg8::M_SOFT; E.o0 = (bf16_t*)(big + BG_P); E.sin = SSb + (size_t)(l * 3 + 1) * T; E.mul = 0.0625f * 1.4426950409f; break;
+        case PH_WO:
+            S.A = (const char*)(big + BG_P); S.B = (const char*)(big + BG_NB); S.bb = 1024L * 1024 * 2;
             E.mode = pg8::M_RES; E.o0 = XG; E.sout = SSb + (size_t)(l * 3 + 2) * T; break;
         case PH_UP: S.nN = 16; S.A = (const char*)XG; S.B = (const char*)(ws + WS_W1 + (size_t)l * 4096 * 1024 * 2);
             E.mode = pg8::M_UP; E.o0 = (bf16_t*)(big + BG_H); E.ldc = FF; E.sin = SSb + (size_t)(l * 3 + 2) * T; break;
@@ -615,7 +677,7 @@
         case PH_CONV: { is_gemm = false;
             const bf16_t* Bc = (const bf16_t*)(big + BG_BC); const bf16_t* Z = (const bf16_t*)(big + BG_Z); bf16_t* Uc = (bf16_t*)(big + BG_UC); const float* cw = INP(16) + (size_t)j * 3 * D;
             for (int i = bx * NTHR + tid; i < T * 128; i += Gn * NTHR) { const int t = i >> 7, c8 = (i & 127) * 8, tl = t & (SEQ - 1); const size_t off = (size_t)t * D + c8;
-                const u32x4 z0 = *(const u32x4*)(Z + off), bv = *(const u32x4*)(Bc + off); u32x4 z1 = {0u, 0u, 0u, 0u}, z2 = {0u, 0u, 0u, 0u};
+                const u32x4 z0 = *(const u32x4*)(Z + off), bv = *(const u32x4*)(Bc + off); unsigned zu = 0u; asm volatile("" : "+v"(zu)); u32x4 z1 = {zu, zu, zu, zu}, z2 = {zu, zu, zu, zu};
                 if (tl >= 1) z1 = *(const u32x4*)(Z + off - D); if (tl >= 2) z2 = *(const u32x4*)(Z + off - 2 * D);
                 f32x4 o0, o1;
 #pragma unroll
@@ -627,7 +689,7 @@
                 *(u32x4*)(Uc + off) = pg8::pack8(o0, o1); }
         } break;
         case PH_CONVOUT: S.A = (const char*)(big + BG_UC); S.B = (const char*)(ws + WS_WOUT + (size_t)j * 1024 * 1024 * 2);
-            E.mode = pg8::M_RES; E.o0 = XG; E.sout = SSb + (size_t)(l * 3 + 1) * T; break;
+            E.mode = pg8::M_RES; E.o0 = XG; E.sout = SSb + (size_t)(l * 3 + 1) * T; do_sync = false; break;
         case PH_NORM2: is_gemm = false;
             for (int ci = bx; ci < BATCH * NCH; ci += Gn) norm_chunk_to_uext<true>(XG, INP(3) + 2 * D, (bf16_t*)(big + BG_UEXT), ci, lds, wave, lane);
             { SsmIn si{INP(6), INP(7), INP(8), INP(9), INP(10), INP(11), INP(12), ws}; for (int g = bx; g < SG; g += Gn) build_ssm(si, 1, g, lds, tid); }
```

Result: faster. 4.220 ms (-8.7%).
